# Performance work log

Hardware: AMD Instinct MI355X
Metric: run time of the kernel (lower is better)

Reference implementation:

```python
"""One inference step of a 1-layer hybrid streaming encoder (Hymba-style parallel head groups: differential attention + Griffin RG-LRU, then a squared-ReLU MLP).

Inputs:
  x_prompt   (BATCH, SEQ, D_MODEL)          first SEQ frames of BATCH new streams, positions 0..SEQ-1
  x_sample   (DEC_BATCH, DEC_SEQ, D_MODEL)  next DEC_SEQ frames of DEC_BATCH running streams, positions PAST_LEN..PAST_LEN+DEC_SEQ-1
  cache_k    (DEPTH, DEC_BATCH, PAST_LEN, N_KV_HEADS, 2*HEAD_DIM)  rotated keys [k1 | k2] of the cached frames
  cache_v    (DEPTH, DEC_BATCH, PAST_LEN, N_KV_HEADS, V_DIM)       values of the cached frames
  state_conv (DEPTH, DEC_BATCH, CONV_WIDTH-1, LRU_WIDTH)           last 3 inputs of the RG-LRU causal depthwise conv
  state_lru  (DEPTH, DEC_BATCH, LRU_WIDTH)                         RG-LRU hidden state h_{t-1}
  followed by the weights (leading DEPTH axis).

Returns the tuple
  (y_prompt (BATCH, SEQ, D_MODEL),
   y_sample (DEC_BATCH, DEC_SEQ, D_MODEL),
   k_prompt (DEPTH, BATCH, SEQ, N_KV_HEADS, 2*HEAD_DIM),
   v_prompt (DEPTH, BATCH, SEQ, N_KV_HEADS, V_DIM),
   conv_prompt (DEPTH, BATCH, CONV_WIDTH-1, LRU_WIDTH),
   lru_prompt (DEPTH, BATCH, LRU_WIDTH),
   k_sample (DEPTH, DEC_BATCH, DEC_SEQ, N_KV_HEADS, 2*HEAD_DIM),
   v_sample (DEPTH, DEC_BATCH, DEC_SEQ, N_KV_HEADS, V_DIM),
   conv_sample (DEPTH, DEC_BATCH, CONV_WIDTH-1, LRU_WIDTH),
   lru_sample (DEPTH, DEC_BATCH, LRU_WIDTH))
"""
import math
import jax, jax.numpy as jnp
from jax import lax

D_MODEL = 4096
BATCH = 4
SEQ = 4096
DEPTH = 1
DEC_BATCH = 32
DEC_SEQ = 64
PAST_LEN = 2048

CHUNK = 64
Q_BLOCK = 128
N_HEADS = 8
N_KV_HEADS = 4
GROUP = N_HEADS // N_KV_HEADS
HEAD_DIM = 128
V_DIM = 2 * HEAD_DIM
ATTN_WIDTH = N_HEADS * V_DIM
LRU_WIDTH = D_MODEL - ATTN_WIDTH
LRU_BLOCKS = 16
LRU_BLOCK = LRU_WIDTH // LRU_BLOCKS
CONV_WIDTH = 4
C_LRU = 8.0
ROT_DIM = HEAD_DIM // 4
ROPE_THETA = 500000.0
D_FF = 4 * D_MODEL
EPS = 1e-6
Q_COLS = N_HEADS * 2 * HEAD_DIM
K_COLS = N_KV_HEADS * 2 * HEAD_DIM
V_COLS = N_KV_HEADS * V_DIM
IN_COLS = Q_COLS + K_COLS + V_COLS + 2 * LRU_WIDTH


def lambda_init_fn(layer_idx):
    return 0.8 - 0.6 * math.exp(-0.3 * layer_idx)


def rms_norm(x, g):
    xf = x.astype(jnp.float32)
    y = xf * lax.rsqrt(jnp.mean(xf * xf, axis=-1, keepdims=True) + EPS)
    return (y * g.astype(jnp.float32)).astype(x.dtype)


def rope_partial(x, pos):
    half = ROT_DIM // 2
    T = x.shape[1]
    inv = ROPE_THETA ** (-jnp.arange(half, dtype=jnp.float32) / half)
    ang = pos.astype(jnp.float32)[:, None] * inv[None, :]
    bshape = (1, T) + (1,) * (x.ndim - 3) + (half,)
    cos = jnp.cos(ang).reshape(bshape)
    sin = jnp.sin(ang).reshape(bshape)
    xf = x.astype(jnp.float32)
    x1 = xf[..., :half]
    x2 = xf[..., half:ROT_DIM]
    out = jnp.concatenate([x1 * cos - x2 * sin, x2 * cos + x1 * sin, xf[..., ROT_DIM:]], axis=-1)
    return out.astype(x.dtype)


def diff_attention(q, k, v, q_pos, k_pos, lam):
    s = jnp.einsum('bqhgcd,bkhcd->bhgcqk', q, k).astype(jnp.float32) * (HEAD_DIM ** -0.5)
    chunk_end = (q_pos // CHUNK + 1) * CHUNK
    visible = k_pos[None, :] < chunk_end[:, None]
    s = jnp.where(visible, s, -1e30)
    p = jax.nn.softmax(s, axis=-1)
    a = p[:, :, :, 0] - lam * p[:, :, :, 1]
    return jnp.einsum('bhgqk,bkhe->bqhge', a.astype(v.dtype), v)


def prompt_attention(q, k, v, lam):
    B, T = q.shape[0], q.shape[1]
    nb = T // Q_BLOCK
    qb = q.reshape((B, nb, Q_BLOCK) + q.shape[2:]).swapaxes(0, 1)
    k_pos = jnp.arange(T)

    def one_block(args):
        q_i, i = args
        q_pos = i * Q_BLOCK + jnp.arange(Q_BLOCK)
        return diff_attention(q_i, k, v, q_pos, k_pos, lam)

    ob = lax.map(one_block, (qb, jnp.arange(nb)))
    return ob.swapaxes(0, 1).reshape((B, T) + ob.shape[3:])


def causal_conv(x, prev, w, b):
    T = x.shape[1]
    xp = jnp.concatenate([prev.astype(x.dtype), x], axis=1)
    acc = b.astype(x.dtype)
    for j in range(CONV_WIDTH):
        acc = acc + xp[:, j:j + T] * w[j]
    return acc, xp[:, -(CONV_WIDTH - 1):]


def rg_lru(x, h0, ga_w, ga_b, gx_w, gx_b, lru_lam):
    B, T, _ = x.shape
    xb = x.reshape(B, T, LRU_BLOCKS, LRU_BLOCK)
    r = jax.nn.sigmoid((jnp.einsum('btnc,ncd->btnd', xb, ga_w) + ga_b).astype(jnp.float32)).reshape(B, T, LRU_WIDTH)
    i = jax.nn.sigmoid((jnp.einsum('btnc,ncd->btnd', xb, gx_w) + gx_b).astype(jnp.float32)).reshape(B, T, LRU_WIDTH)
    log_a = -C_LRU * r * jax.nn.softplus(-lru_lam.astype(jnp.float32))
    a = jnp.exp(log_a)
    u = jnp.sqrt(-jnp.expm1(2.0 * log_a)) * (i * x.astype(jnp.float32))

    def step(h, au):
        a_t, u_t = au
        h = a_t * h + u_t
        return h, h

    hT, hs = lax.scan(step, h0.astype(jnp.float32), (a.swapaxes(0, 1), u.swapaxes(0, 1)))
    return hs.swapaxes(0, 1).astype(x.dtype), hT


def trunk_layer(x, pos, k_past, v_past, conv_prev, h0, lp, lam_init):
    (g_mix, w_in, conv_w, conv_b, ga_w, ga_b, gx_w, gx_b, lru_lam,
     lq1, lk1, lq2, lk2, subln_g, w_out, g_mlp, w_up, w_down) = lp
    B, T, _ = x.shape
    xn = rms_norm(x, g_mix)
    proj = xn @ w_in
    o1 = Q_COLS
    o2 = o1 + K_COLS
    o3 = o2 + V_COLS
    o4 = o3 + LRU_WIDTH
    q = rope_partial(proj[..., :o1].reshape(B, T, N_KV_HEADS, GROUP, 2, HEAD_DIM), pos)
    k = rope_partial(proj[..., o1:o2].reshape(B, T, N_KV_HEADS, 2, HEAD_DIM), pos)
    v = proj[..., o2:o3].reshape(B, T, N_KV_HEADS, V_DIM)
    xr = proj[..., o3:o4]
    gr = proj[..., o4:]
    f32 = jnp.float32
    lam = (jnp.exp(jnp.sum(lq1.astype(f32) * lk1.astype(f32)))
           - jnp.exp(jnp.sum(lq2.astype(f32) * lk2.astype(f32))) + lam_init)
    if k_past is None:
        o = prompt_attention(q, k, v, lam)
    else:
        P = k_past.shape[1]
        k_all = jnp.concatenate([k_past.reshape(B, P, N_KV_HEADS, 2, HEAD_DIM).astype(k.dtype), k], axis=1)
        v_all = jnp.concatenate([v_past.astype(v.dtype), v], axis=1)
        o = diff_attention(q, k_all, v_all, pos, jnp.arange(P + T), lam)
    o = (rms_norm(o, subln_g) * (1.0 - lam_init)).reshape(B, T, ATTN_WIDTH)
    xc, conv_state = causal_conv(xr, conv_prev, conv_w, conv_b)
    hs, hT = rg_lru(xc, h0, ga_w, ga_b, gx_w, gx_b, lru_lam)
    y_lru = hs * jax.nn.gelu(gr)
    h = x + jnp.concatenate([o, y_lru], axis=-1) @ w_out
    z = rms_norm(h, g_mlp) @ w_up
    h = h + jnp.square(jax.nn.relu(z)) @ w_down
    return h, k.reshape(B, T, N_KV_HEADS, 2 * HEAD_DIM), v, conv_state, hT.astype(x.dtype)


def setup_inputs(seed: int = 0) -> dict:
    key = jax.random.key(seed)
    ks = jax.random.split(key, 26)
    f32 = jnp.float32

    def nrm(k, shape, s):
        return jax.random.normal(k, shape, f32) * s

    u = jax.random.uniform(ks[14], (DEPTH, LRU_WIDTH), f32, 0.9, 0.999)
    a = u ** (1.0 / C_LRU)
    lru_lambda = jnp.log(a) - jnp.log1p(-a)
    return {
        'x_prompt': nrm(ks[0], (BATCH, SEQ, D_MODEL), 1.0),
        'x_sample': nrm(ks[1], (DEC_BATCH, DEC_SEQ, D_MODEL), 1.0),
        'cache_k': nrm(ks[2], (DEPTH, DEC_BATCH, PAST_LEN, N_KV_HEADS, 2 * HEAD_DIM), 1.0),
        'cache_v': nrm(ks[3], (DEPTH, DEC_BATCH, PAST_LEN, N_KV_HEADS, V_DIM), 1.0),
        'state_conv': nrm(ks[4], (DEPTH, DEC_BATCH, CONV_WIDTH - 1, LRU_WIDTH), 1.0),
        'state_lru': nrm(ks[5], (DEPTH, DEC_BATCH, LRU_WIDTH), 0.5),
        'norm_mix': 1.0 + nrm(ks[6], (DEPTH, D_MODEL), 0.02),
        'w_in': nrm(ks[7], (DEPTH, D_MODEL, IN_COLS), D_MODEL ** -0.5),
        'conv_w': nrm(ks[8], (DEPTH, CONV_WIDTH, LRU_WIDTH), CONV_WIDTH ** -0.5),
        'conv_b': nrm(ks[9], (DEPTH, LRU_WIDTH), 0.01),
        'gate_a_w': nrm(ks[10], (DEPTH, LRU_BLOCKS, LRU_BLOCK, LRU_BLOCK), LRU_BLOCK ** -0.5),
        'gate_a_b': nrm(ks[11], (DEPTH, LRU_BLOCKS, LRU_BLOCK), 0.01),
        'gate_x_w': nrm(ks[12], (DEPTH, LRU_BLOCKS, LRU_BLOCK, LRU_BLOCK), LRU_BLOCK ** -0.5),
        'gate_x_b': nrm(ks[13], (DEPTH, LRU_BLOCKS, LRU_BLOCK), 0.01),
        'lru_lambda': lru_lambda,
        'lambda_q1': nrm(ks[15], (DEPTH, HEAD_DIM), 0.1),
        'lambda_k1': nrm(ks[16], (DEPTH, HEAD_DIM), 0.1),
        'lambda_q2': nrm(ks[17], (DEPTH, HEAD_DIM), 0.1),
        'lambda_k2': nrm(ks[18], (DEPTH, HEAD_DIM), 0.1),
        'subln_g': 1.0 + nrm(ks[19], (DEPTH, V_DIM), 0.02),
        'w_out': nrm(ks[20], (DEPTH, ATTN_WIDTH + LRU_WIDTH, D_MODEL), (ATTN_WIDTH + LRU_WIDTH) ** -0.5),
        'norm_mlp': 1.0 + nrm(ks[21], (DEPTH, D_MODEL), 0.02),
        'w_up': nrm(ks[22], (DEPTH, D_MODEL, D_FF), D_MODEL ** -0.5),
        'w_down': nrm(ks[23], (DEPTH, D_FF, D_MODEL), D_FF ** -0.5),
        'norm_final': 1.0 + nrm(ks[24], (D_MODEL,), 0.02),
    }


def reference(x_prompt, x_sample, cache_k, cache_v, state_conv, state_lru,
              norm_mix, w_in, conv_w, conv_b, gate_a_w, gate_a_b, gate_x_w, gate_x_b,
              lru_lambda, lambda_q1, lambda_k1, lambda_q2, lambda_k2, subln_g,
              w_out, norm_mlp, w_up, w_down, norm_final):
    Bp, Tp, _ = x_prompt.shape
    Bs, Ts, _ = x_sample.shape
    P = cache_k.shape[2]
    pos_p = jnp.arange(Tp)
    pos_s = P + jnp.arange(Ts)
    hp = x_prompt
    hs = x_sample
    kp_l, vp_l, cp_l, lp_l = [], [], [], []
    ks_l, vs_l, cs_l, ls_l = [], [], [], []
    for l in range(DEPTH):
        lp = (norm_mix[l], w_in[l], conv_w[l], conv_b[l], gate_a_w[l], gate_a_b[l],
              gate_x_w[l], gate_x_b[l], lru_lambda[l], lambda_q1[l], lambda_k1[l],
              lambda_q2[l], lambda_k2[l], subln_g[l], w_out[l], norm_mlp[l], w_up[l], w_down[l])
        lam_init = lambda_init_fn(l)
        conv0 = jnp.zeros((Bp, CONV_WIDTH - 1, LRU_WIDTH), x_prompt.dtype)
        h0 = jnp.zeros((Bp, LRU_WIDTH), jnp.float32)
        hp, kp, vp, cp, lpr = trunk_layer(hp, pos_p, None, None, conv0, h0, lp, lam_init)
        hs, kn, vn, cn, lsn = trunk_layer(hs, pos_s, cache_k[l], cache_v[l], state_conv[l], state_lru[l], lp, lam_init)
        kp_l.append(kp); vp_l.append(vp); cp_l.append(cp); lp_l.append(lpr)
        ks_l.append(kn); vs_l.append(vn); cs_l.append(cn); ls_l.append(lsn)
    y_prompt = rms_norm(hp, norm_final)
    y_sample = rms_norm(hs, norm_final)
    k_prompt = jnp.stack(kp_l)
    v_prompt = jnp.stack(vp_l)
    conv_prompt = jnp.stack(cp_l)
    lru_prompt = jnp.stack(lp_l)
    k_sample = jnp.stack(ks_l)
    v_sample = jnp.stack(vs_l)
    conv_sample = jnp.stack(cs_l)
    lru_sample = jnp.stack(ls_l)
    return (y_prompt, y_sample, k_prompt, v_prompt, conv_prompt, lru_prompt,
            k_sample, v_sample, conv_sample, lru_sample)
```

## Files before the change

### kernel.hip

```cpp
#include <hip/hip_runtime.h>
#include <cstdio>
#include <cstdint>
namespace pg8 {
#define PG8_LAS __attribute__((address_space(3)))
typedef unsigned short bf16_t;
typedef short bf16x8 __attribute__((ext_vector_type(8)));
typedef float f32x4 __attribute__((ext_vector_type(4)));
typedef unsigned u32x4 __attribute__((ext_vector_type(4)));
constexpr int BM = 256, BK = 64, HALF = 128, HTB = HALF * BK * 2  , STAGE_BYTES = 8 * HTB, NXCD = 8, WGM = 8;

__host__ __device__ __forceinline__ int lds_byte(int r, int c) { const int st = (r >> 4) * 2 + (c >> 5), rr = r & 15, cc = c & 31, ob = rr * 64 + cc * 2; return st * 1024 + (ob ^ (((ob >> 9) & 1) << 5)); }
__host__ __device__ __forceinline__ void stage_rc(int b, int& R, int& C) { const int st = b / 1024, sb = b % 1024, swz = sb ^ (((sb >> 9) & 1) << 5); R = (st >> 1) * 16 + swz / 64; C = (st & 1) * 32 + (swz % 64) / 2; }
__host__ __device__ __forceinline__ int perm32(int rho) { const int n = rho >> 4, i = rho & 15; return 8 * (i >> 2) + 4 * n + (i & 3); }

struct Unit { int pm, pn; };
struct Gemm { const bf16_t* A; const bf16_t* Bt; int M, N, K; };

struct StaticOrder {
    int nM, nN, nwg, G, c;
    __host__ __device__ void init(int M, int N, int G_, int c_) { nM = M / BM; nN = N / BM; nwg = nM * nN; G = G_; c = c_; }
    __host__ __device__ bool next(int i, Unit& u) const {
        const long L = (long)i * G + c; if (L >= nwg) return false;
        int wgid = (int)L; { const int q = nwg / NXCD, r = nwg % NXCD, xcd = wgid % NXCD, off = wgid / NXCD; wgid = (xcd < r ? xcd * (q + 1) : r * (q + 1) + (xcd - r) * q) + off; }
        const int nig = WGM * nN, gid = wgid / nig, fm = gid * WGM, gsz = (nM - fm) < WGM ? (nM - fm) : WGM;
        u.pm = fm + ((wgid % nig) % gsz); u.pn = (wgid % nig) / gsz; return true;
    }
    __device__ __forceinline__ void a_ready(const Unit&) const {}
    __device__ __forceinline__ void done(const Unit&) const {}
};

__device__ __forceinline__ unsigned cvt_pk_bf16(float lo, float hi) { unsigned r; asm volatile("v_cvt_pk_bf16_f32 %0, %1, %2" : "=v"(r) : "v"(lo), "v"(hi)); return r; }
typedef float f32x2 __attribute__((ext_vector_type(2)));
template <class Epi, class Sched, bool ALIGN_EPI = false, bool SP2 = false>
__device__ __forceinline__ void gemm_phase(PG8_LAS unsigned char* lds, const Gemm g, const Sched& S, const Epi& E) {
    const int tid = threadIdx.x, wid = __builtin_amdgcn_readfirstlane(tid >> 6), lane = tid & 63, wr = wid >> 2, wc = wid & 3, fr = lane & 15, fq = lane >> 4;
    const int K = g.K, nt = K / BK;
    unsigned voffA[2], voffB[2];
#pragma unroll
    for (int i = 0; i < 2; ++i) { int R, C; stage_rc(tid * 16 + i * 8192, R, C); const int Rb = Epi::PERM ? ((R & ~31) + perm32(R & 31)) : R;
        voffA[i] = (unsigned)(R * K + C) * 2u; voffB[i] = (unsigned)(Rb * K + C) * 2u; }
    const size_t kstep = (size_t)(BK * 2);
    const size_t hstep = (size_t)HALF * K * 2;
    const size_t tstep = 2 * hstep;
    const unsigned ldsw = (unsigned)wid * 1024u;
    const int aoff = lds_byte(wr * 64 + fr, fq * 8), boff = lds_byte(wc * 32 + fr, fq * 8);
#define PG8_SA(b, h) (((b) * 2 + (h)) * HTB)
#define PG8_SB(b, h) ((4 + (b) * 2 + (h)) * HTB)
#define PG8_STAGE(bufoff, gbase, voff) do { _Pragma("unroll") for (int _i = 0; _i < 2; ++_i) \
        __builtin_amdgcn_global_load_lds((const unsigned*)((const char*)(gbase) + (voff)[_i]), (PG8_LAS unsigned*)(lds + (bufoff) + ldsw + _i * 8192), 16, 0, 0); } while (0)
#define PG8_LDA(dst, b, h) do { _Pragma("unroll") for (int m = 0; m < 4; ++m) _Pragma("unroll") for (int k = 0; k < 2; ++k) dst[m][k] = *(const PG8_LAS bf16x8*)(lds + PG8_SA(b, h) + aoff + m * 2048 + k * 1024); } while (0)
#define PG8_LDB(dst, b, h) do { _Pragma("unroll") for (int n = 0; n < 2; ++n) _Pragma("unroll") for (int k = 0; k < 2; ++k) dst[n][k] = *(const PG8_LAS bf16x8*)(lds + PG8_SB(b, h) + boff + n * 2048 + k * 1024); } while (0)
#define PG8_MMA(ai, bj, At, Bt) do { __builtin_amdgcn_s_setprio(1); _Pragma("unroll") for (int m = 0; m < 4; ++m) _Pragma("unroll") for (int n = 0; n < 2; ++n) _Pragma("unroll") for (int k = 0; k < 2; ++k) \
        acc[ai][bj][m][n] = __builtin_amdgcn_mfma_f32_16x16x32_bf16(Bt[n][k], At[m][k], acc[ai][bj][m][n], 0, 0, 0); __builtin_amdgcn_s_setprio(0); } while (0)
#define PG8_WAIT_V(n) asm volatile("s_waitcnt vmcnt(" #n ")" ::: "memory")
#define PG8_WAIT_L(n) asm volatile("s_waitcnt lgkmcnt(" #n ")" ::: "memory")
#define PG8_BAR __builtin_amdgcn_s_barrier()
#define PG8_SCHED __builtin_amdgcn_sched_barrier(0)
    Unit cur, nxt; int ui = 0;
    if (!S.next(0, cur)) return;
    f32x4 acc[2][2][4][2];
#pragma unroll
    for (int a = 0; a < 2; ++a)
#pragma unroll
        for (int b = 0; b < 2; ++b)
#pragma unroll
            for (int m = 0; m < 4; ++m)
#pragma unroll
                for (int n = 0; n < 2; ++n) acc[a][b][m][n] = (f32x4){0.f, 0.f, 0.f, 0.f};
    bf16x8 At[4][2], B0[2][2], B1[2][2];
    const char* cA = (const char*)g.A + (size_t)cur.pm * tstep; const char* cB = (const char*)g.Bt + (size_t)cur.pn * tstep;
    S.a_ready(cur);
    if constexpr (SP2) {
        PG8_STAGE(PG8_SB(0, 0), cB, voffB); PG8_STAGE(PG8_SB(0, 1), cB + hstep, voffB); PG8_STAGE(PG8_SA(0, 0), cA, voffA); PG8_STAGE(PG8_SA(0, 1), cA + hstep, voffA);
        if (wr == 1) PG8_BAR;
        PG8_WAIT_V(2); PG8_BAR;
        PG8_STAGE(PG8_SB(1, 0), cB + kstep, voffB); PG8_STAGE(PG8_SA(1, 0), cA + kstep, voffA); PG8_STAGE(PG8_SB(1, 1), cB + hstep + kstep, voffB);
        PG8_WAIT_V(6); PG8_BAR;
    } else {
        PG8_STAGE(PG8_SB(0, 0), cB, voffB); PG8_STAGE(PG8_SA(0, 0), cA, voffA); PG8_STAGE(PG8_SB(0, 1), cB + hstep, voffB); PG8_STAGE(PG8_SA(0, 1), cA + hstep, voffA);
        if (wr == 1) PG8_BAR;
        PG8_WAIT_V(4); PG8_BAR;
        PG8_STAGE(PG8_SB(1, 0), cB + kstep, voffB); PG8_STAGE(PG8_SA(1, 0), cA + kstep, voffA); PG8_STAGE(PG8_SB(1, 1), cB + hstep + kstep, voffB);
        PG8_WAIT_V(6); PG8_BAR;
    }
    for (;;) {
        const bool has_next = S.next(ui + 1, nxt);
        const char* nA = has_next ? (const char*)g.A + (size_t)nxt.pm * tstep : cA; const char* nB = has_next ? (const char*)g.Bt + (size_t)nxt.pn * tstep : cB;
        for (int t = 0; t < nt; t += 2) {
            const bool last = (t == nt - 2);
            const char* a1 = cA + (size_t)(t + 1) * kstep;
            const char* a2 = last ? nA : cA + (size_t)(t + 2) * kstep; const char* b2 = last ? nB : cB + (size_t)(t + 2) * kstep;
            const char* a3 = a2 + kstep; const char* b3 = b2 + kstep;
            if (last && has_next) S.a_ready(nxt);
            if constexpr (SP2) {
            PG8_LDB(B0, 0, 0); PG8_LDB(B1, 0, 1); PG8_SCHED; PG8_LDA(At, 0, 0); PG8_STAGE(PG8_SA(1, 1), a1 + hstep, voffA);
            PG8_WAIT_V(8); PG8_WAIT_L(0); PG8_BAR; PG8_MMA(0, 0, At, B0); PG8_MMA(0, 1, At, B1); PG8_BAR; PG8_SCHED;
            PG8_LDA(At, 0, 1); PG8_STAGE(PG8_SB(0, 0), b2, voffB); PG8_STAGE(PG8_SB(0, 1), b2 + hstep, voffB); PG8_STAGE(PG8_SA(0, 0), a2, voffA);
            PG8_WAIT_V(8); PG8_WAIT_L(0); PG8_BAR; PG8_MMA(1, 0, At, B0); PG8_MMA(1, 1, At, B1); PG8_BAR; PG8_SCHED;
            PG8_LDB(B0, 1, 0); PG8_LDB(B1, 1, 1); PG8_SCHED; PG8_LDA(At, 1, 0); PG8_STAGE(PG8_SA(0, 1), a2 + hstep, voffA);
            PG8_WAIT_V(8); PG8_WAIT_L(0); PG8_BAR; PG8_MMA(0, 0, At, B0); PG8_MMA(0, 1, At, B1); PG8_BAR; PG8_SCHED;
            PG8_LDA(At, 1, 1); PG8_STAGE(PG8_SB(1, 0), b3, voffB); PG8_STAGE(PG8_SB(1, 1), b3 + hstep, voffB); PG8_STAGE(PG8_SA(1, 0), a3, voffA);
            PG8_WAIT_V(8); PG8_WAIT_L(0); PG8_BAR; PG8_MMA(1, 0, At, B0); PG8_MMA(1, 1, At, B1); PG8_BAR; PG8_SCHED;
            } else {
            PG8_LDB(B0, 0, 0); PG8_SCHED; PG8_LDA(At, 0, 0); PG8_STAGE(PG8_SA(1, 1), a1 + hstep, voffA);
            PG8_WAIT_L(8); PG8_BAR; PG8_WAIT_L(0); PG8_MMA(0, 0, At, B0); PG8_BAR; PG8_SCHED;
            PG8_LDB(B1, 0, 1); PG8_STAGE(PG8_SB(0, 0), b2, voffB);
            PG8_BAR; PG8_WAIT_L(0); PG8_MMA(0, 1, At, B1); PG8_BAR;
            PG8_LDA(At, 0, 1); PG8_STAGE(PG8_SA(0, 0), a2, voffA);
            PG8_BAR; PG8_WAIT_L(0); PG8_MMA(1, 0, At, B0); PG8_BAR; PG8_SCHED;
            PG8_STAGE(PG8_SB(0, 1), b2 + hstep, voffB);
            PG8_WAIT_V(6); PG8_BAR; PG8_MMA(1, 1, At, B1); PG8_BAR;
            PG8_LDB(B0, 1, 0); PG8_SCHED; PG8_LDA(At, 1, 0); PG8_STAGE(PG8_SA(0, 1), a2 + hstep, voffA);
            PG8_WAIT_L(8); PG8_BAR; PG8_WAIT_L(0); PG8_MMA(0, 0, At, B0); PG8_BAR; PG8_SCHED;
            PG8_LDB(B1, 1, 1); PG8_STAGE(PG8_SB(1, 0), b3, voffB);
            PG8_BAR; PG8_WAIT_L(0); PG8_MMA(0, 1, At, B1); PG8_BAR;
            PG8_LDA(At, 1, 1); PG8_STAGE(PG8_SA(1, 0), a3, voffA);
            PG8_BAR; PG8_WAIT_L(0); PG8_MMA(1, 0, At, B0); PG8_BAR; PG8_SCHED;
            PG8_STAGE(PG8_SB(1, 1), b3 + hstep, voffB);
            PG8_WAIT_V(6); PG8_BAR; PG8_MMA(1, 1, At, B1); PG8_BAR;
            }
        }
        if constexpr (ALIGN_EPI) { if (wr == 0) PG8_BAR; }
        if constexpr (!Epi::AFTER_DRAIN) { E(acc, cur, wr, wc, fr, fq); S.done(cur); }
        if (!has_next) break;
#pragma unroll
        for (int a = 0; a < 2; ++a)
#pragma unroll
            for (int b = 0; b < 2; ++b)
#pragma unroll
                for (int m = 0; m < 4; ++m)
#pragma unroll
                    for (int n = 0; n < 2; ++n) acc[a][b][m][n] = (f32x4){0.f, 0.f, 0.f, 0.f};
        cur = nxt; cA = nA; cB = nB; ++ui;
        if constexpr (ALIGN_EPI) { if (wr == 1) PG8_BAR; }
    }
    PG8_WAIT_V(0);
    if constexpr (!ALIGN_EPI) { if (wr == 0) PG8_BAR; }
    PG8_BAR;
    if constexpr (Epi::AFTER_DRAIN) { E.fused(acc, cur, wr, wc, fr, fq, lds, wid, lane); S.done(cur); }
#undef PG8_SA
#undef PG8_SB
#undef PG8_STAGE
#undef PG8_LDA
#undef PG8_LDB
#undef PG8_MMA
#undef PG8_WAIT_V
#undef PG8_WAIT_L
#undef PG8_BAR
#undef PG8_SCHED
}
}
#ifndef PG8_SP2
#define PG8_SP2 true
#endif
#ifndef PG8_ALIGN
#define PG8_ALIGN true
#endif

constexpr int NWAVES = 8;
#ifndef MK_N_LAUNCHES
#define MK_N_LAUNCHES 7
#endif
constexpr int N_PHASES = 7;
constexpr int N_LAUNCHES = MK_N_LAUNCHES;

constexpr int D = 4096, MP = 16384, MS = 2048, M = MP + MS;
constexpr int TP = 4096, TS = 64, PAST = 2048, TKS = PAST + TS;
constexpr int NIN = 8192, DFF = 16384, LW = 2048;
constexpr float EPS = 1e-6f;
constexpr float QSCALE = 0.08838834764831845f * 1.4426950408889634f;
constexpr float LAM_INIT = 0.2f;
constexpr size_t O_Y = 0, O_KP = 75497472, O_VP = 92274688, O_CP = 109051904, O_LP = 109076480, O_KS = 109084672, O_VS = 111181824, O_CS = 113278976, O_LS = 113475584, O_END = 113541120;

constexpr size_t MiB = 1u << 20;
constexpr size_t WS_CTL = 0, CTL_ZERO_BYTES = 1 * MiB;
constexpr size_t WS_TAB = 1 * MiB;
constexpr size_t WS_GWT = 2 * MiB;
constexpr size_t WS_WIN = 4 * MiB, WS_WOUT = 68 * MiB, WS_WUP = 100 * MiB, WS_WDN = 228 * MiB;
constexpr size_t WS_HN = 356 * MiB;
constexpr size_t WS_Z = 500 * MiB;
constexpr size_t WS_XN = 500 * MiB;
constexpr size_t WS_QB = 644 * MiB;
constexpr size_t WS_KP = 716 * MiB;
constexpr size_t WS_KS = 748 * MiB;
constexpr size_t WS_VTP = 880 * MiB;
constexpr size_t WS_VTS = 912 * MiB;
constexpr size_t WS_XR = 1044 * MiB;
constexpr size_t WS_GG = 1116 * MiB;
constexpr size_t WS_END = 1188 * MiB;
constexpr int CW_TMO = 0, CW_CODE = 1, CW_QCTR = 64, CW_BAR = 4096, CW_RSS1 = 16384, CW_RSS2 = 36864;

constexpr int RING_BYTES = 131072, LDSCTL_OFF = RING_BYTES, MISC_OFF = LDSCTL_OFF + 320, LDS_BYTES = 147456;

#define GAS __attribute__((address_space(1)))
#define LAS __attribute__((address_space(3)))
typedef unsigned short bf16;
typedef unsigned v4u __attribute__((ext_vector_type(4)));
typedef unsigned v2u __attribute__((ext_vector_type(2)));
typedef float f32x4 __attribute__((ext_vector_type(4)));
typedef float f32x16 __attribute__((ext_vector_type(16)));
typedef short bf16x8 __attribute__((ext_vector_type(8)));
typedef GAS unsigned gu32;
#define RLX_AGENT __ATOMIC_RELAXED, __HIP_MEMORY_SCOPE_AGENT
#define LDS_WAIT() asm volatile("s_waitcnt lgkmcnt(0)" ::: "memory")
#define VM_WAIT() asm volatile("s_waitcnt vmcnt(0)" ::: "memory")
#define RAW_BAR() __builtin_amdgcn_s_barrier()
__device__ __forceinline__ unsigned f2bf(float f) { unsigned u = __builtin_bit_cast(unsigned, f); return (u + 0x7fffu + ((u >> 16) & 1u)) >> 16; }
__device__ __forceinline__ unsigned pk2(float lo, float hi) { return f2bf(lo) | (f2bf(hi) << 16); }
__device__ __forceinline__ float bf2f(unsigned short b) { return __builtin_bit_cast(float, (unsigned)b << 16); }
__device__ __forceinline__ float wave_sum(float v) {
#pragma unroll
    for (int o = 1; o < 64; o <<= 1) v += __shfl_xor(v, o);
    return v;
}

#define XB_TMO      128
#define XB_XCNT(j)  (256  + 64 * (j))
#define XB_XSUB(j)  (1280 + 64 * (j))
#define XB_XGEN(j)  (2304 + 64 * (j))
#define XB_TOP      3328
#define XB_TOPGEN   3392
#define XCD_BAR_WORDS 3456
#define XB_SPIN_CAP (1u << 18)

__device__ __forceinline__ unsigned xb_ld(unsigned* p)              { return __hip_atomic_load(p, __ATOMIC_RELAXED, __HIP_MEMORY_SCOPE_AGENT); }
__device__ __forceinline__ unsigned xb_add(unsigned* p, unsigned v) { return __hip_atomic_fetch_add(p, v, __ATOMIC_RELAXED, __HIP_MEMORY_SCOPE_AGENT); }
__device__ __forceinline__ unsigned xb_xcc_id() { return (unsigned)__builtin_amdgcn_s_getreg((3 << 11) | 20) & 0xFu; }
#define XB_SPIN(cond, bar) do { unsigned _sp = 0; while (cond) { __builtin_amdgcn_s_sleep(1); \
    if ((++_sp & 255u) == 0u) { if (xb_ld(&(bar)[XB_TMO])) break; if (_sp > XB_SPIN_CAP) { atomicAdd(&(bar)[XB_TMO], 1u); break; } } } } while (0)

struct XcdBarrier {
    unsigned* bar; unsigned x;
    volatile LAS unsigned* st;
};

__device__ __forceinline__ XcdBarrier xcd_barrier_post(unsigned* bar, volatile LAS unsigned* st) {
    XcdBarrier b; b.bar = bar; b.x = xb_xcc_id(); b.st = st;
    if (threadIdx.x == 0) (void)xb_add(&bar[XB_XCNT(b.x)], 1u);
    return b;
}
__device__ __forceinline__ void xcd_barrier_complete(unsigned* bar, unsigned x, unsigned& nloc, unsigned& nx) {
    const unsigned G = gridDim.x * gridDim.y * gridDim.z;
    unsigned sum, cnt, mine, sp = 0u;
    for (;;) {
        sum = 0u; cnt = 0u; mine = 0u;
#pragma unroll
        for (unsigned j = 0; j < 16; ++j) { const unsigned c = xb_ld(&bar[XB_XCNT(j)]); sum += c; cnt += (c > 0u) ? 1u : 0u; mine = (j == x) ? c : mine; }
        if (sum == G) break;
        __builtin_amdgcn_s_sleep(1);
        if ((++sp & 255u) == 0u) { if (xb_ld(&bar[XB_TMO])) break; if (sp > XB_SPIN_CAP) { atomicAdd(&bar[XB_TMO], 1u); break; } }
    }
    nloc = mine > 0u ? mine : 1u; nx = cnt > 0u ? cnt : 1u;
}

__device__ __forceinline__ void xcd_barrier(const XcdBarrier& b) {
    asm volatile("s_waitcnt vmcnt(0)" ::: "memory");
    __syncthreads();
    if (threadIdx.x == 0) {
        unsigned* bar = b.bar;
        __builtin_amdgcn_s_waitcnt(0);
        unsigned nloc = b.st[0], nx = b.st[1];
        if (nloc == 0u) { xcd_barrier_complete(bar, b.x, nloc, nx); b.st[0] = nloc; b.st[1] = nx; }
        const unsigned old = xb_add(&bar[XB_XSUB(b.x)], 1u);
        const unsigned gen = old / nloc;
        if (old + 1u == (gen + 1u) * nloc) {
            __builtin_amdgcn_fence(__ATOMIC_RELEASE, "agent");
            asm volatile("s_waitcnt vmcnt(0)" ::: "memory");
            const unsigned og = xb_add(&bar[XB_TOP], 1u);
            const unsigned tg = og / nx;
            if (og + 1u == (tg + 1u) * nx) xb_add(&bar[XB_TOPGEN], 1u);
            else XB_SPIN(xb_ld(&bar[XB_TOPGEN]) == tg, bar);
            __builtin_amdgcn_fence(__ATOMIC_ACQUIRE, "agent");
            xb_add(&bar[XB_XGEN(b.x)], 1u);
            asm volatile("s_waitcnt vmcnt(0)" ::: "memory");
        } else {
            XB_SPIN(xb_ld(&bar[XB_XGEN(b.x)]) == gen, bar);
            __builtin_amdgcn_fence(__ATOMIC_ACQUIRE, "agent");
            asm volatile("s_waitcnt vmcnt(0)" ::: "memory");
        }
    }
    __syncthreads();
}

struct Args { const float* in[25]; float* out; unsigned char* ws; int ph_lo, ph_hi; };

namespace pg8 {
struct EpiProj {
    static constexpr bool PERM = true, AFTER_DRAIN = false;
    bf16_t *QB, *KP, *KS, *VTP, *VTS, *XR, *GG; float* out; const float* tab;
    __device__ __forceinline__ void operator()(const f32x4 (&acc)[2][2][4][2], const Unit& u, int wr, int wc, int fr, int fq) const {
        const int pn = u.pn; const bool prompt = u.pm < 64;
        const int rbase = u.pm * BM + wr * 64 + fr, cbase = wc * 32 + 8 * fq;
#pragma unroll
        for (int ai = 0; ai < 2; ++ai)
#pragma unroll
            for (int m = 0; m < 4; ++m) {
                const int r = rbase + ai * HALF + m * 16;
                f32x4 v[2][2];
#pragma unroll
                for (int bj = 0; bj < 2; ++bj)
#pragma unroll
                    for (int n = 0; n < 2; ++n) v[bj][n] = acc[ai][bj][m][n];
                if (pn < 12) {
                    if (wc == 0) {
                        const int pos = prompt ? (r & 4095) : (PAST + (r & 63));
                        const float* tc = tab + pos * 16 + 8 * (fq & 1);
#pragma unroll
                        for (int n = 0; n < 2; ++n) {
                            const f32x4 cs = *(const f32x4*)(tc + 4 * n), sn = *(const f32x4*)(tc + 65536 + 4 * n);
#pragma unroll
                            for (int bj = 0; bj < 2; ++bj) {
                                const f32x4 x = v[bj][n]; f32x4 p;
#pragma unroll
                                for (int i = 0; i < 4; ++i) p[i] = __shfl_xor(x[i], 32);
                                v[bj][n] = (fq < 2) ? (x * cs - p * sn) : (x * cs + p * sn);
                            }
                        }
                    }
                    if (pn < 8) {
                        bf16_t* dst = QB + (size_t)r * 2048 + pn * 256 + cbase;
#pragma unroll
                        for (int bj = 0; bj < 2; ++bj) { const f32x4 a = v[bj][0] * QSCALE, b = v[bj][1] * QSCALE; u32x4 w; w.x = cvt_pk_bf16(a[0], a[1]); w.y = cvt_pk_bf16(a[2], a[3]); w.z = cvt_pk_bf16(b[0], b[1]); w.w = cvt_pk_bf16(b[2], b[3]);
                            *(u32x4*)(dst + bj * HALF) = w; }
                    } else {
                        const int kvh = pn - 8;
                        float* fo = out + (prompt ? (O_KP + (size_t)r * 1024) : (O_KS + (size_t)(r - MP) * 1024)) + kvh * 256 + cbase;
                        bf16_t* dst = (prompt ? (KP + (size_t)r * 1024) : (KS + ((size_t)((r - MP) >> 6) * TKS + PAST + (r & 63)) * 1024)) + kvh * 256 + cbase;
#pragma unroll
                        for (int bj = 0; bj < 2; ++bj) { const f32x4 a = v[bj][0], b = v[bj][1]; *(f32x4*)(fo + bj * HALF) = a; *(f32x4*)(fo + bj * HALF + 4) = b;
                            u32x4 w; w.x = cvt_pk_bf16(a[0], a[1]); w.y = cvt_pk_bf16(a[2], a[3]); w.z = cvt_pk_bf16(b[0], b[1]); w.w = cvt_pk_bf16(b[2], b[3]); *(u32x4*)(dst + bj * HALF) = w; }
                    }
                } else if (pn < 16) {
                    const int kvh = pn - 12;
                    float* fo = out + (prompt ? (O_VP + (size_t)r * 1024) : (O_VS + (size_t)(r - MP) * 1024)) + kvh * 256 + cbase;
                    bf16_t* vt; size_t ldv;
                    if (prompt) { vt = VTP + ((size_t)((r >> 12) * 4 + kvh) * 256) * TP + (r & 4095); ldv = TP; }
                    else { vt = VTS + ((size_t)(((r - MP) >> 6) * 4 + kvh) * 256) * TKS + PAST + (r & 63); ldv = TKS; }
#pragma unroll
                    for (int bj = 0; bj < 2; ++bj) { const f32x4 a = v[bj][0], b = v[bj][1]; *(f32x4*)(fo + bj * HALF) = a; *(f32x4*)(fo + bj * HALF + 4) = b;
                        bf16_t* vp = vt + (size_t)(bj * HALF + cbase) * ldv;
#pragma unroll
                        for (int i = 0; i < 4; ++i) { vp[(size_t)i * ldv] = (bf16_t)f2bf(a[i]); vp[(size_t)(4 + i) * ldv] = (bf16_t)f2bf(b[i]); } }
                } else if (pn < 24) {
                    bf16_t* dst = XR + (size_t)r * 2048 + (pn - 16) * 256 + cbase;
#pragma unroll
                    for (int bj = 0; bj < 2; ++bj) { const f32x4 a = v[bj][0], b = v[bj][1]; u32x4 w; w.x = cvt_pk_bf16(a[0], a[1]); w.y = cvt_pk_bf16(a[2], a[3]); w.z = cvt_pk_bf16(b[0], b[1]); w.w = cvt_pk_bf16(b[2], b[3]);
                        *(u32x4*)(dst + bj * HALF) = w; }
                } else {
                    bf16_t* dst = GG + (size_t)r * 2048 + (pn - 24) * 256 + cbase;
#pragma unroll
                    for (int bj = 0; bj < 2; ++bj) { f32x4 a = v[bj][0], b = v[bj][1];
#pragma unroll
                        for (int i = 0; i < 4; ++i) { { const float x = a[i], y = 1.5957691216f * (x + 0.044715f * x * x * x); a[i] = x / (1.0f + __expf(-y)); }
                                                      { const float x = b[i], y = 1.5957691216f * (x + 0.044715f * x * x * x); b[i] = x / (1.0f + __expf(-y)); } }
                        u32x4 w; w.x = cvt_pk_bf16(a[0], a[1]); w.y = cvt_pk_bf16(a[2], a[3]); w.z = cvt_pk_bf16(b[0], b[1]); w.w = cvt_pk_bf16(b[2], b[3]); *(u32x4*)(dst + bj * HALF) = w; }
                }
            }
    }
};
struct EpiRes1 {
    static constexpr bool PERM = true, AFTER_DRAIN = false;
    const float *xp, *xs; float* hout; bf16_t* HN; float* rss;
    __device__ __forceinline__ void operator()(const f32x4 (&acc)[2][2][4][2], const Unit& u, int wr, int wc, int fr, int fq) const {
        const int rbase = u.pm * BM + wr * 64 + fr, col0 = u.pn * BM + wc * 32 + 8 * fq; const bool prompt = u.pm < 64;
#pragma unroll
        for (int ai = 0; ai < 2; ++ai)
#pragma unroll
            for (int m = 0; m < 4; ++m) {
                const int r = rbase + ai * HALF + m * 16;
                const float* xr = (prompt ? xp + (size_t)r * D : xs + (size_t)(r - MP) * D) + col0;
                float* ho = hout + (size_t)r * D + col0; bf16_t* hb = HN + (size_t)r * D + col0; float ss = 0.f;
#pragma unroll
                for (int bj = 0; bj < 2; ++bj) { const f32x4 a = acc[ai][bj][m][0] + *(const f32x4*)(xr + bj * HALF), b = acc[ai][bj][m][1] + *(const f32x4*)(xr + bj * HALF + 4);
                    *(f32x4*)(ho + bj * HALF) = a; *(f32x4*)(ho + bj * HALF + 4) = b;
                    ss += (a[0] * a[0] + a[1] * a[1]) + (a[2] * a[2] + a[3] * a[3]) + (b[0] * b[0] + b[1] * b[1]) + (b[2] * b[2] + b[3] * b[3]);
                    u32x4 w; w.x = cvt_pk_bf16(a[0], a[1]); w.y = cvt_pk_bf16(a[2], a[3]); w.z = cvt_pk_bf16(b[0], b[1]); w.w = cvt_pk_bf16(b[2], b[3]); *(u32x4*)(hb + bj * HALF) = w; }
                ss += __shfl_xor(ss, 16); ss += __shfl_xor(ss, 32);
                if (fq == 0) atomicAdd(rss + r, ss);
            }
    }
};
struct EpiUp {
    static constexpr bool PERM = true, AFTER_DRAIN = false;
    bf16_t* Z; const float* rss;
    __device__ __forceinline__ void operator()(const f32x4 (&acc)[2][2][4][2], const Unit& u, int wr, int wc, int fr, int fq) const {
        const int rbase = u.pm * BM + wr * 64 + fr, col0 = u.pn * BM + wc * 32 + 8 * fq;
#pragma unroll
        for (int ai = 0; ai < 2; ++ai)
#pragma unroll
            for (int m = 0; m < 4; ++m) {
                const int r = rbase + ai * HALF + m * 16;
                const float sc = 1.0f / sqrtf(rss[r] * (1.0f / D) + EPS);
                bf16_t* dst = Z + (size_t)r * DFF + col0;
#pragma unroll
                for (int bj = 0; bj < 2; ++bj) { f32x4 a = acc[ai][bj][m][0], b = acc[ai][bj][m][1];
#pragma unroll
                    for (int i = 0; i < 4; ++i) { const float x = fmaxf(a[i], 0.f) * sc, y = fmaxf(b[i], 0.f) * sc; a[i] = x * x; b[i] = y * y; }
                    u32x4 w; w.x = cvt_pk_bf16(a[0], a[1]); w.y = cvt_pk_bf16(a[2], a[3]); w.z = cvt_pk_bf16(b[0], b[1]); w.w = cvt_pk_bf16(b[2], b[3]); *(u32x4*)(dst + bj * HALF) = w; }
            }
    }
};
struct EpiDown {
    static constexpr bool PERM = true, AFTER_DRAIN = false;
    float* h; float* rss;
    __device__ __forceinline__ void operator()(const f32x4 (&acc)[2][2][4][2], const Unit& u, int wr, int wc, int fr, int fq) const {
        const int rbase = u.pm * BM + wr * 64 + fr, col0 = u.pn * BM + wc * 32 + 8 * fq;
#pragma unroll
        for (int ai = 0; ai < 2; ++ai)
#pragma unroll
            for (int m = 0; m < 4; ++m) {
                const int r = rbase + ai * HALF + m * 16;
                float* ho = h + (size_t)r * D + col0; float ss = 0.f;
#pragma unroll
                for (int bj = 0; bj < 2; ++bj) { const f32x4 a = acc[ai][bj][m][0] + *(const f32x4*)(ho + bj * HALF), b = acc[ai][bj][m][1] + *(const f32x4*)(ho + bj * HALF + 4);
                    *(f32x4*)(ho + bj * HALF) = a; *(f32x4*)(ho + bj * HALF + 4) = b;
                    ss += (a[0] * a[0] + a[1] * a[1]) + (a[2] * a[2] + a[3] * a[3]) + (b[0] * b[0] + b[1] * b[1]) + (b[2] * b[2] + b[3] * b[3]); }
                ss += __shfl_xor(ss, 16); ss += __shfl_xor(ss, 32);
                if (fq == 0) atomicAdd(rss + r, ss);
            }
    }
};
}

__device__ __forceinline__ void tr_item(const float* W, int ldw, bf16* WT, size_t ldt, LAS float* scr, int k0, int n0, int lane, const float* kscale) {
#pragma unroll 8
    for (int i = 0; i < 32; ++i) { const int kk = 2 * i + (lane >> 5); float v = W[(size_t)(k0 + kk) * ldw + n0 + (lane & 31)]; if (kscale) v *= kscale[k0 + kk]; scr[kk * 33 + (lane & 31)] = v; }
    LDS_WAIT(); asm volatile("" ::: "memory");
    const int c = lane & 7;
#pragma unroll
    for (int j = 0; j < 4; ++j) { const int n = (lane >> 3) + 8 * j; const LAS float* s = scr + (8 * c) * 33 + n;
        v4u o; o.x = pk2(s[0 * 33], s[1 * 33]); o.y = pk2(s[2 * 33], s[3 * 33]); o.z = pk2(s[4 * 33], s[5 * 33]); o.w = pk2(s[6 * 33], s[7 * 33]);
        *(GAS v4u*)(WT + (size_t)(n0 + n) * ldt + k0 + 8 * c) = o; }
    LDS_WAIT(); asm volatile("" ::: "memory");
}
__device__ __forceinline__ void tr_matrix_item(const float* W, int K, int N, int ldw, bf16* WT, size_t ldt, LAS float* scr, int item, int lane, const float* kscale) {
    const int nblk = N / 32, kb = item / nblk, nb = item % nblk; (void)K;
    tr_item(W, ldw, WT, ldt, scr, 64 * kb, 32 * nb, lane, kscale);
}
__device__ __forceinline__ void rope_entry(int idx, float* tab) {
    const float invt[16] = {1.0f, 0.44036659598350525f, 0.1939227432012558f, 0.08539710193872452f, 0.03760603070259094f, 0.016560440883040428f, 0.007292664609849453f, 0.0032114461064338684f,
                            0.0014142135623842478f, 0.0006227724370546639f, 0.00027424818836152554f, 0.00012076973507646471f, 5.3182957344688475e-05f, 2.34199997066753e-05f, 1.0313385246263351e-05f, 4.541670477919979e-06f};
    const int pos = idx >> 4, j = idx & 15;
    float inv = invt[0];
#pragma unroll
    for (int k = 1; k < 16; ++k) inv = (j == k) ? invt[k] : inv;
    const float angf = (float)pos * inv;
    const double x = (double)angf, q = __builtin_rint(x * 0.63661977236758134308), r = __builtin_fma(-q, 1.57079632679489661923, x) - q * 6.123233995736766e-17, r2 = r * r;
    double s = r2 * (1.0 / 6227020800.0) - 1.0 / 39916800.0; s = s * r2 + 1.0 / 362880.0; s = s * r2 - 1.0 / 5040.0; s = s * r2 + 1.0 / 120.0; s = s * r2 - 1.0 / 6.0; s = s * r2 * r + r;
    double c = r2 * (1.0 / 87178291200.0) - 1.0 / 479001600.0; c = c * r2 + 1.0 / 3628800.0; c = c * r2 - 1.0 / 40320.0; c = c * r2 + 1.0 / 720.0; c = c * r2 - 1.0 / 24.0; c = c * r2 + 0.5; c = 1.0 - c * r2;
    const int qi = ((int)q) & 3;
    const double sn = (qi == 0) ? s : (qi == 1) ? c : (qi == 2) ? -s : -c, cs = (qi == 0) ? c : (qi == 1) ? -s : (qi == 2) ? -c : s;
    tab[idx] = (float)cs; tab[65536 + idx] = (float)sn;
}

namespace att {
#ifndef ATT_SCHED_BETA
#define ATT_SCHED_BETA
#endif
constexpr int KT_BYTES = 32768, STAGE = 65536;
struct Unit { const bf16* Kb; const bf16* Vt; int ldv, ntiles, qrow0, kvh; };
__device__ __forceinline__ void attn_unit(LAS unsigned char* lds, const Unit& U, const bf16* QB, bf16* CAT, const float* subg, float lam) {
    const int tid = threadIdx.x, lane = tid & 63, wid = __builtin_amdgcn_readfirstlane(tid >> 6);
    const int g = wid >> 2, c = (wid >> 1) & 1, qs = wid & 1, ql = lane & 31, h = lane >> 5;
    const int qrow = U.qrow0 + qs * 32 + ql;
    bf16x8 qf[8];
    { const bf16* qp = QB + (size_t)qrow * 2048 + (U.kvh * 2 + g) * 256 + c * 128 + 8 * h;
#pragma unroll
      for (int ks = 0; ks < 8; ++ks) qf[ks] = *(const GAS bf16x8*)(qp + 16 * ks); }
    const int kr = tid >> 5, kcc = (tid & 31) ^ (kr & 15);
    const bf16* ksrc = U.Kb + (size_t)kr * 1024 + kcc * 8;
    const int ve = tid >> 3, vcc = (tid & 7) ^ ((ve >> 1) & 7);
    const bf16* vsrc = U.Vt + (size_t)ve * U.ldv + vcc * 8;
    const size_t vstep = (size_t)64 * U.ldv;
#define ATT_ISSUE(t, st) do { const bf16* kp_ = ksrc + (size_t)(t) * 65536; const bf16* vp_ = vsrc + (size_t)(t) * 64; \
        _Pragma("unroll") for (int j_ = 0; j_ < 4; ++j_) __builtin_amdgcn_global_load_lds((const unsigned*)(kp_ + (size_t)j_ * 16384), (LAS unsigned*)(lds + (st) * STAGE + wid * 1024 + j_ * 8192), 16, 0, 0); \
        _Pragma("unroll") for (int j_ = 0; j_ < 4; ++j_) __builtin_amdgcn_global_load_lds((const unsigned*)(vp_ + j_ * vstep), (LAS unsigned*)(lds + (st) * STAGE + KT_BYTES + wid * 1024 + j_ * 8192), 16, 0, 0); } while (0)
    const int kap = (ql & 0x13) | ((ql & 4) << 1) | ((ql & 8) >> 1);
    const int kbase = kap * 512 + c * 256, ky = 16 * ((kap & 15) ^ h);
    const int vbase = ql * 128, vy = 16 * (((ql >> 1) & 7) ^ h);
    f32x16 O[8];
#pragma unroll
    for (int e = 0; e < 8; ++e)
#pragma unroll
        for (int i = 0; i < 16; ++i) O[e][i] = 0.f;
    float mrun = -__builtin_inff(), lrun = 0.f;
    ATT_ISSUE(0, 0);
    VM_WAIT(); RAW_BAR();
    const int nt = U.ntiles;
    for (int t = 0; t < nt; ++t) {
        const int st = t & 1;
        if (t + 1 < nt) ATT_ISSUE(t + 1, st ^ 1);
        const LAS unsigned char* kt = lds + st * STAGE + kbase;
        const LAS unsigned char* vt = lds + st * STAGE + KT_BYTES + vbase;
#pragma unroll
        for (int beta = 0; beta < 2; ++beta) {
            f32x16 S;
#pragma unroll
            for (int i = 0; i < 16; ++i) S[i] = 0.f;
#pragma unroll
            for (int ks = 0; ks < 8; ++ks) { const bf16x8 kf = *(const LAS bf16x8*)(kt + beta * 16384 + ((32 * ks) ^ ky)); S = __builtin_amdgcn_mfma_f32_32x32x16_bf16(kf, qf[ks], S, 0, 0, 0); }
            float mx = S[0];
#pragma unroll
            for (int i = 1; i < 16; ++i) mx = fmaxf(mx, S[i]);
            mx = fmaxf(mx, __shfl_xor(mx, 32));
            if (__any(mx > mrun + 8.0f)) {
                const float mn = fmaxf(mrun, mx), al = __builtin_amdgcn_exp2f(mrun - mn); mrun = mn; lrun *= al;
#pragma unroll
                for (int e = 0; e < 8; ++e) O[e] = O[e] * al;
            }
            float ps = 0.f; unsigned pw[8];
#pragma unroll
            for (int i = 0; i < 16; i += 2) { const float p0 = __builtin_amdgcn_exp2f(S[i] - mrun), p1 = __builtin_amdgcn_exp2f(S[i + 1] - mrun); ps += p0 + p1; pw[i >> 1] = pk2(p0, p1); }
            lrun += ps;
            bf16x8 pb[2];
#pragma unroll
            for (int j = 0; j < 2; ++j) { v4u w; w.x = pw[4 * j]; w.y = pw[4 * j + 1]; w.z = pw[4 * j + 2]; w.w = pw[4 * j + 3]; pb[j] = __builtin_bit_cast(bf16x8, w); }
#pragma unroll
            for (int e = 0; e < 8; ++e)
#pragma unroll
                for (int j = 0; j < 2; ++j) { const bf16x8 vf = *(const LAS bf16x8*)(vt + e * 4096 + ((32 * (2 * beta + j)) ^ vy)); O[e] = __builtin_amdgcn_mfma_f32_32x32x16_bf16(vf, pb[j], O[e], 0, 0, 0); }
            ATT_SCHED_BETA;
        }
        VM_WAIT(); RAW_BAR();
    }
#undef ATT_ISSUE
    lrun += __shfl_xor(lrun, 32);
    const float inv = 1.0f / lrun;
    LAS float* X = (LAS float*)(lds + (g * 2 + qs) * 32768);
    if (c == 1) {
#pragma unroll
        for (int e = 0; e < 8; ++e)
#pragma unroll
            for (int i = 0; i < 16; ++i) X[(e * 16 + i) * 64 + lane] = O[e][i] * inv;
    }
    LDS_WAIT(); RAW_BAR();
    if (c == 0) {
        float ss = 0.f;
#pragma unroll
        for (int e = 0; e < 8; ++e) {
#pragma unroll
            for (int i = 0; i < 16; ++i) { const float o = O[e][i] * inv - lam * X[(e * 16 + i) * 64 + lane]; O[e][i] = o; ss += o * o; }
            asm volatile("" : "+v"(ss) :: "memory"); }
        ss += __shfl_xor(ss, 32);
        const float rs = (1.0f - LAM_INIT) / sqrtf(ss * (1.0f / 256.0f) + EPS);
        bf16* orow = CAT + (size_t)qrow * D + (U.kvh * 2 + g) * 256 + 4 * h;
#pragma unroll
        for (int e = 0; e < 8; ++e) {
#pragma unroll
            for (int i4 = 0; i4 < 4; ++i4) { const int e0 = 32 * e + 8 * i4; const f32x4 gv = *(const f32x4*)(subg + e0 + 4 * h);
                v2u w; w.x = pk2(O[e][4 * i4] * rs * gv[0], O[e][4 * i4 + 1] * rs * gv[1]); w.y = pk2(O[e][4 * i4 + 2] * rs * gv[2], O[e][4 * i4 + 3] * rs * gv[3]);
                *(GAS v2u*)(orow + e0) = w; }
            asm volatile("" ::: "memory"); }
    }
    LDS_WAIT(); RAW_BAR();
}
}

namespace lru {
constexpr int XP_OFF = 0, XC_OFF = 34816, XCB_OFF = 67584, CR_OFF = 84992, SEG_OFF = 88064, HC_OFF = 92160, XCB_PITCH = 272;
__device__ __forceinline__ float sigm(float x) { return 1.0f / (1.0f + expf(-x)); }
__device__ __forceinline__ void lru_unit(LAS unsigned char* lds, int row0, int T, int n, const float* cprev, const float* h0, float* conv_out, float* h_out,
                                         const bf16* XR, const bf16* GG, bf16* CAT, const bf16* GWT, const float* conv_w, const float* conv_b, const float* ga_b, const float* gx_b, const float* lam) {
    const int tid = threadIdx.x, lane = tid & 63, wid = __builtin_amdgcn_readfirstlane(tid >> 6);
    const int ch = tid & 127, rg = __builtin_amdgcn_readfirstlane(tid >> 7), gch = n * 128 + ch;
    LAS float* XP = (LAS float*)(lds + XP_OFF); LAS float* XC = (LAS float*)(lds + XC_OFF); LAS unsigned char* XCB = lds + XCB_OFF;
    LAS float* CR = (LAS float*)(lds + CR_OFF); LAS float* SEG = (LAS float*)(lds + SEG_OFF); LAS float* HC = (LAS float*)(lds + HC_OFF);
    const float w0 = conv_w[gch], w1 = conv_w[2048 + gch], w2 = conv_w[4096 + gch], w3 = conv_w[6144 + gch], cb = conv_b[gch];
    const int cha = 16 * wid + (lane & 15), g4 = lane >> 4;
    const float ba = ga_b[n * 128 + cha], bx = gx_b[n * 128 + cha], sp = log1pf(expf(-lam[n * 128 + cha]));
    bf16x8 bfr[2][4];
#pragma unroll
    for (int gt = 0; gt < 2; ++gt)
#pragma unroll
        for (int ks = 0; ks < 4; ++ks) bfr[gt][ks] = *(const GAS bf16x8*)(GWT + ((size_t)(n * 256 + gt * 128 + cha)) * 128 + 32 * ks + 8 * g4);
    if (rg == 0) HC[ch] = h0 ? h0[gch] : 0.f;
    if (tid < 384) CR[tid] = cprev ? cprev[(tid >> 7) * 2048 + gch] : 0.f;
    LDS_WAIT(); RAW_BAR();
    float hlast = 0.f;
    const int nch = T / 64;
    for (int cs = 0; cs < nch; ++cs) {
        const int t0 = row0 + cs * 64;
        if (tid < 384) XP[tid] = CR[(cs & 1) * 384 + tid];
#pragma unroll
        for (int jj = 0; jj < 2; ++jj) { const int q = tid + 512 * jj, r = q >> 4, k = q & 15;
            const v4u raw = *(const GAS v4u*)(XR + (size_t)(t0 + r) * 2048 + n * 128 + 8 * k);
            f32x4 a, b; a[0] = __builtin_bit_cast(float, raw.x << 16); a[1] = __builtin_bit_cast(float, raw.x & 0xffff0000u); a[2] = __builtin_bit_cast(float, raw.y << 16); a[3] = __builtin_bit_cast(float, raw.y & 0xffff0000u);
            b[0] = __builtin_bit_cast(float, raw.z << 16); b[1] = __builtin_bit_cast(float, raw.z & 0xffff0000u); b[2] = __builtin_bit_cast(float, raw.w << 16); b[3] = __builtin_bit_cast(float, raw.w & 0xffff0000u);
            *(LAS f32x4*)(XP + (3 + r) * 128 + 8 * k) = a; *(LAS f32x4*)(XP + (3 + r) * 128 + 8 * k + 4) = b;
            if (r >= 61) { LAS float* cr = CR + ((cs + 1) & 1) * 384 + (r - 61) * 128 + 8 * k; *(LAS f32x4*)cr = a; *(LAS f32x4*)(cr + 4) = b; } }
        LDS_WAIT(); RAW_BAR();
        { float a0 = XP[(16 * rg) * 128 + ch], a1 = XP[(16 * rg + 1) * 128 + ch], a2 = XP[(16 * rg + 2) * 128 + ch];
#pragma unroll
          for (int i = 0; i < 16; ++i) { const int r = 16 * rg + i; const float a3 = XP[(r + 3) * 128 + ch];
              float xc = cb + a0 * w0; xc += a1 * w1; xc += a2 * w2; xc += a3 * w3;
              XC[r * 128 + ch] = xc; *(LAS unsigned short*)(XCB + r * XCB_PITCH + 2 * ch) = (unsigned short)f2bf(xc); a0 = a1; a1 = a2; a2 = a3; } }
        LDS_WAIT(); RAW_BAR();
        pg8::f32x4 acc[4][2];
#pragma unroll
        for (int rb = 0; rb < 4; ++rb) { acc[rb][0] = (pg8::f32x4){0.f, 0.f, 0.f, 0.f}; acc[rb][1] = (pg8::f32x4){0.f, 0.f, 0.f, 0.f};
#pragma unroll
            for (int ks = 0; ks < 4; ++ks) { const bf16x8 af = *(const LAS bf16x8*)(XCB + (16 * rb + (lane & 15)) * XCB_PITCH + (32 * ks + 8 * g4) * 2);
                acc[rb][0] = __builtin_amdgcn_mfma_f32_16x16x32_bf16(af, bfr[0][ks], acc[rb][0], 0, 0, 0); acc[rb][1] = __builtin_amdgcn_mfma_f32_16x16x32_bf16(af, bfr[1][ks], acc[rb][1], 0, 0, 0); } }
#pragma unroll
        for (int rb = 0; rb < 4; ++rb)
#pragma unroll
            for (int i = 0; i < 4; ++i) { const int t = 16 * rb + 4 * g4 + i;
                const float r = sigm(acc[rb][0][i] + ba), ig = sigm(acc[rb][1][i] + bx), la = -8.0f * r * sp, a = expf(la), mult = sqrtf(-expm1f(2.0f * la));
                const float xc = XC[t * 128 + cha]; XP[t * 128 + cha] = a; XC[t * 128 + cha] = mult * (ig * xc); }
        LDS_WAIT(); RAW_BAR();
        { float H = 0.f, P = 1.f;
#pragma unroll
          for (int i = 0; i < 16; ++i) { const int r = 16 * rg + i; const float a = XP[r * 128 + ch], u = XC[r * 128 + ch]; H = a * H + u; P *= a; XC[r * 128 + ch] = H; XP[r * 128 + ch] = P; }
          SEG[(rg * 128 + ch) * 2] = P; SEG[(rg * 128 + ch) * 2 + 1] = H; }
        LDS_WAIT(); RAW_BAR();
        { float hin = HC[ch];
          for (int s = 0; s < rg; ++s) hin = SEG[(s * 128 + ch) * 2] * hin + SEG[(s * 128 + ch) * 2 + 1];
          const bf16* gp = GG + (size_t)(t0 + 16 * rg) * 2048 + n * 128 + ch; bf16* op = CAT + (size_t)(t0 + 16 * rg) * D + 2048 + n * 128 + ch;
          float hh = 0.f;
#pragma unroll
          for (int i = 0; i < 16; ++i) { const int r = 16 * rg + i; hh = XC[r * 128 + ch] + XP[r * 128 + ch] * hin; const float gv = bf2f(gp[(size_t)i * 2048]); op[(size_t)i * D] = (bf16)f2bf(hh * gv); }
          hlast = hh; }
        LDS_WAIT(); RAW_BAR();
        if (rg == 3) HC[ch] = hlast;
    }
    LDS_WAIT(); RAW_BAR();
    if (rg == 3) h_out[gch] = hlast;
    if (tid < 384) conv_out[(tid >> 7) * 2048 + gch] = CR[(nch & 1) * 384 + tid];
    LDS_WAIT(); RAW_BAR();
}
}

__global__ void __launch_bounds__(NWAVES * 64, 2) mega_fwd(Args args) {
    extern __shared__ __attribute__((aligned(16))) unsigned char lds_raw[];
    LAS unsigned char* lds = (LAS unsigned char*)lds_raw;
    volatile LAS unsigned* MISC = (volatile LAS unsigned*)(lds + MISC_OFF);
    const int tid = threadIdx.x, lane = tid & 63, wave = __builtin_amdgcn_readfirstlane(tid >> 6);
    const int G = gridDim.x, bx = blockIdx.x;
    const int vcu = (G % 8 == 0) ? (bx % 8) * (G / 8) + bx / 8 : bx;
    unsigned char* ws = args.ws;
    gu32* ctl = (gu32*)(ws + WS_CTL);
    float* out = args.out;
    const float* x_prompt = args.in[0]; const float* x_sample = args.in[1]; const float* cache_k = args.in[2]; const float* cache_v = args.in[3];
    const float* state_conv = args.in[4]; const float* state_lru = args.in[5]; const float* norm_mix = args.in[6]; const float* w_in = args.in[7];
    const float* conv_w = args.in[8]; const float* conv_b = args.in[9]; const float* gate_a_w = args.in[10]; const float* gate_a_b = args.in[11];
    const float* gate_x_w = args.in[12]; const float* gate_x_b = args.in[13]; const float* lru_lambda = args.in[14];
    const float* lq1 = args.in[15]; const float* lk1 = args.in[16]; const float* lq2 = args.in[17]; const float* lk2 = args.in[18]; const float* subln_g = args.in[19];
    const float* w_out = args.in[20]; const float* norm_mlp = args.in[21]; const float* w_up = args.in[22]; const float* w_down = args.in[23]; const float* norm_final = args.in[24];
    bf16* WIN = (bf16*)(ws + WS_WIN); bf16* WOUT = (bf16*)(ws + WS_WOUT); bf16* WUP = (bf16*)(ws + WS_WUP); bf16* WDN = (bf16*)(ws + WS_WDN);
    bf16* HN = (bf16*)(ws + WS_HN); bf16* Z = (bf16*)(ws + WS_Z); bf16* XN = (bf16*)(ws + WS_XN); bf16* CAT = XN; bf16* QB = (bf16*)(ws + WS_QB);
    bf16* KP = (bf16*)(ws + WS_KP); bf16* KS = (bf16*)(ws + WS_KS); bf16* VTP = (bf16*)(ws + WS_VTP); bf16* VTS = (bf16*)(ws + WS_VTS);
    bf16* XR = (bf16*)(ws + WS_XR); bf16* GG = (bf16*)(ws + WS_GG); bf16* GWT = (bf16*)(ws + WS_GWT); float* TAB = (float*)(ws + WS_TAB);
    float* RSS1 = (float*)(ws + WS_CTL) + CW_RSS1; float* RSS2 = (float*)(ws + WS_CTL) + CW_RSS2;

    for (int u = tid; u < (LDS_BYTES - LDSCTL_OFF) / 4; u += NWAVES * 64) ((LAS unsigned*)(lds + LDSCTL_OFF))[u] = 0u;
    __syncthreads();
    XcdBarrier bar; bar.bar = (unsigned*)(ctl + CW_BAR); bar.x = 0; bar.st = nullptr;
    if (N_LAUNCHES == 1) bar = xcd_barrier_post((unsigned*)(ctl + CW_BAR), MISC + 8);
#define GRID_BAR() do { if (N_LAUNCHES == 1) xcd_barrier(bar); } while (0)
    const int lo = args.ph_lo, hi = args.ph_hi;
#ifndef PH_MASK
#define PH_MASK 0x7f
#endif
#define IN(k) (((PH_MASK >> (k)) & 1) && lo <= (k) && (k) < hi)
#define BOTH(k) (IN(k) && IN((k) + 1))

    if (IN(0)) {
        LAS float* scr = (LAS float*)(lds + wave * 16384);
        const int gw = vcu * NWAVES + wave, NGW = G * NWAVES;
        constexpr int I_IN = 64 * 256, I_OUT = 64 * 128, I_UP = 64 * 512, I_DN = 256 * 128, I_CV = 128 * 256, I_GW = 32 * 8;
        constexpr int NITEMS = I_IN + I_OUT + I_UP + I_DN + I_CV + I_GW;
        for (int it = gw; it < NITEMS; it += NGW) {
            int r = it;
            if (r < I_IN) { tr_matrix_item(w_in, D, NIN, NIN, WIN, D, scr, r, lane, nullptr); continue; } r -= I_IN;
            if (r < I_OUT) { tr_matrix_item(w_out, D, D, D, WOUT, D, scr, r, lane, nullptr); continue; } r -= I_OUT;
            if (r < I_UP) { tr_matrix_item(w_up, D, DFF, DFF, WUP, D, scr, r, lane, norm_mlp); continue; } r -= I_UP;
            if (r < I_DN) { tr_matrix_item(w_down, DFF, D, D, WDN, DFF, scr, r, lane, nullptr); continue; } r -= I_DN;
            if (r < I_CV) { const int sl = r >> 8, sb = sl >> 2, kvh = sl & 3;
                tr_matrix_item(cache_v + (size_t)sb * PAST * 1024 + kvh * 256, PAST, 256, 1024, VTS + (size_t)sl * 256 * TKS, TKS, scr, r & 255, lane, nullptr); continue; } r -= I_CV;
            { const int gi = r >> 3, gt = gi >> 4, nb = gi & 15;
              tr_matrix_item((gt ? gate_x_w : gate_a_w) + (size_t)nb * 16384, 128, 128, 128, GWT + (size_t)(nb * 256 + gt * 128) * 128, 128, scr, r & 7, lane, nullptr); }
        }
        for (int m = gw; m < M; m += NGW) {
            const GAS f32x4* xr = (const GAS f32x4*)(m < MP ? x_prompt + (size_t)m * D : x_sample + (size_t)(m - MP) * D) + lane;
            f32x4 v[16]; float s = 0.f;
#pragma unroll
            for (int j = 0; j < 16; ++j) { v[j] = xr[64 * j]; s += (v[j][0] * v[j][0] + v[j][1] * v[j][1]) + (v[j][2] * v[j][2] + v[j][3] * v[j][3]); }
            const float rstd = 1.0f / sqrtf(wave_sum(s) * (1.0f / D) + EPS);
            GAS v2u* o8 = (GAS v2u*)(XN + (size_t)m * D) + lane;
#pragma unroll
            for (int j = 0; j < 16; ++j) { const f32x4 gv = ((const GAS f32x4*)norm_mix)[lane + 64 * j]; v2u w; w.x = pk2(v[j][0] * rstd * gv[0], v[j][1] * rstd * gv[1]); w.y = pk2(v[j][2] * rstd * gv[2], v[j][3] * rstd * gv[3]); o8[64 * j] = w; }
        }
        for (int rr = gw; rr < 32 * PAST; rr += NGW) {
            const int sb = rr >> 11, t = rr & 2047;
            const GAS f32x4* src = (const GAS f32x4*)(cache_k + (size_t)rr * 1024); GAS v4u* dst = (GAS v4u*)(KS + ((size_t)sb * TKS + t) * 1024);
#pragma unroll
            for (int j = 0; j < 2; ++j) { const f32x4 a = src[j * 128 + lane * 2], b = src[j * 128 + lane * 2 + 1]; v4u w; w.x = pk2(a[0], a[1]); w.y = pk2(a[2], a[3]); w.z = pk2(b[0], b[1]); w.w = pk2(b[2], b[3]); dst[j * 64 + lane] = w; }
        }
        for (int jb = gw; jb < 1024; jb += NGW) rope_entry(jb * 64 + lane, TAB);
        if (BOTH(0)) GRID_BAR();
    }

    if (IN(1)) {
        pg8::Gemm g{XN, WIN, M, NIN, D}; pg8::StaticOrder S; S.init(M, NIN, G, bx);
        pg8::EpiProj E{QB, KP, KS, VTP, VTS, XR, GG, out, TAB};
        pg8::gemm_phase<pg8::EpiProj, pg8::StaticOrder, PG8_ALIGN, PG8_SP2>(lds, g, S, E);
        if (BOTH(1)) GRID_BAR();
    }

    if (IN(2)) {
#ifndef P2_NO_LRU
        for (int u = bx; u < 64 + 512; u += G) {
            if (u < 64) { const int b = u >> 4, n = u & 15;
                lru::lru_unit(lds, b * TP, TP, n, nullptr, nullptr, out + O_CP + (size_t)b * 3 * LW, out + O_LP + (size_t)b * LW, XR, GG, CAT, GWT, conv_w, conv_b, gate_a_b, gate_x_b, lru_lambda);
            } else { const int v = u - 64, sb = v >> 4, n = v & 15;
                lru::lru_unit(lds, MP + sb * TS, TS, n, state_conv + (size_t)sb * 3 * LW, state_lru + (size_t)sb * LW, out + O_CS + (size_t)sb * 3 * LW, out + O_LS + (size_t)sb * LW, XR, GG, CAT, GWT, conv_w, conv_b, gate_a_b, gate_x_b, lru_lambda);
            }
        }
#endif
#ifndef P2_NO_ATT
        float lam;
        { const float d1 = wave_sum(lq1[lane] * lk1[lane] + lq1[lane + 64] * lk1[lane + 64]), d2 = wave_sum(lq2[lane] * lk2[lane] + lq2[lane + 64] * lk2[lane + 64]); lam = expf(d1) - expf(d2) + LAM_INIT; }
        for (;;) {
            if (tid == 0) MISC[16] = __hip_atomic_fetch_add((unsigned*)(ctl + CW_QCTR), 1u, RLX_AGENT);
            LDS_WAIT(); RAW_BAR();
            const int idx = (int)MISC[16];
            LDS_WAIT(); RAW_BAR();
            if (idx >= 1152) break;
            att::Unit U;
            int pu = -1, su = -1;
            if (idx < 496) pu = idx; else if (idx < 624) su = idx - 496; else pu = idx - 128;
            if (su >= 0) { const int sb = su >> 2, kvh = su & 3; U.Kb = KS + (size_t)sb * TKS * 1024 + kvh * 256; U.Vt = VTS + (size_t)(sb * 4 + kvh) * 256 * TKS; U.ldv = TKS; U.ntiles = TKS / 64; U.qrow0 = MP + sb * TS; U.kvh = kvh; }
            else { const int qc = 63 - (pu >> 4), bk = pu & 15, b = bk >> 2, kvh = bk & 3; U.Kb = KP + (size_t)b * TP * 1024 + kvh * 256; U.Vt = VTP + (size_t)(b * 4 + kvh) * 256 * TP; U.ldv = TP; U.ntiles = qc + 1; U.qrow0 = b * TP + qc * 64; U.kvh = kvh; }
            att::attn_unit(lds, U, QB, CAT, subln_g, lam);
        }
#endif
        if (BOTH(2)) GRID_BAR();
    }

    if (IN(3)) {
        pg8::Gemm g{CAT, WOUT, M, D, D}; pg8::StaticOrder S; S.init(M, D, G, bx);
        pg8::EpiRes1 E{x_prompt, x_sample, out + O_Y, HN, RSS1};
        pg8::gemm_phase<pg8::EpiRes1, pg8::StaticOrder, PG8_ALIGN, PG8_SP2>(lds, g, S, E);
        if (BOTH(3)) GRID_BAR();
    }

    if (IN(4)) {
        pg8::Gemm g{HN, WUP, M, DFF, D}; pg8::StaticOrder S; S.init(M, DFF, G, bx);
        pg8::EpiUp E{Z, RSS1};
        pg8::gemm_phase<pg8::EpiUp, pg8::StaticOrder, PG8_ALIGN, PG8_SP2>(lds, g, S, E);
        if (BOTH(4)) GRID_BAR();
    }

    if (IN(5)) {
        pg8::Gemm g{Z, WDN, M, D, DFF}; pg8::StaticOrder S; S.init(M, D, G, bx);
        pg8::EpiDown E{out + O_Y, RSS2};
        pg8::gemm_phase<pg8::EpiDown, pg8::StaticOrder, PG8_ALIGN, PG8_SP2>(lds, g, S, E);
        if (BOTH(5)) GRID_BAR();
    }

    if (IN(6)) {
        const int gw = vcu * NWAVES + wave, NGW = G * NWAVES;
        for (int m = gw; m < M; m += NGW) {
            GAS f32x4* yr = (GAS f32x4*)(out + O_Y + (size_t)m * D) + lane;
            const float rstd = 1.0f / sqrtf(RSS2[m] * (1.0f / D) + EPS);
#pragma unroll
            for (int j = 0; j < 16; ++j) { const f32x4 gv = ((const GAS f32x4*)norm_final)[lane + 64 * j]; yr[64 * j] = yr[64 * j] * rstd * gv; }
        }
    }
#undef IN
#undef BOTH
#undef GRID_BAR
}

extern "C" void kernel_launch(void* const* d_in, const int* in_sizes, int n_in, void* d_out, int out_size, void* d_ws, size_t ws_size, hipStream_t stream) {
    static int grid = 0;
    if (grid == 0) {
        if (n_in != 25 || in_sizes[0] != MP * D || (size_t)out_size != O_END || ws_size < WS_END) { fprintf(stderr, "kernel_launch: unexpected shapes (n_in %d, in0 %d, out %d, ws %zu); nothing launched\n", n_in, n_in > 0 ? in_sizes[0] : -1, out_size, ws_size); grid = -1; return; }
        int dev = 0, cus = 0, per_cu = 0;
        if (hipGetDevice(&dev) != hipSuccess || hipDeviceGetAttribute(&cus, hipDeviceAttributeMultiprocessorCount, dev) != hipSuccess) { grid = -1; return; }
        if (hipFuncSetAttribute((const void*)mega_fwd, hipFuncAttributeMaxDynamicSharedMemorySize, LDS_BYTES) != hipSuccess) { fprintf(stderr, "kernel_launch: hipFuncSetAttribute failed\n"); grid = -1; return; }
        if (hipOccupancyMaxActiveBlocksPerMultiprocessor(&per_cu, (const void*)mega_fwd, NWAVES * 64, LDS_BYTES) != hipSuccess || per_cu < 1) { fprintf(stderr, "kernel_launch: occupancy query reports %d workgroups per CU\n", per_cu); }
        (void)hipGetLastError();
        grid = cus;
    }
    if (grid < 0) return;
    if (hipMemsetAsync((char*)d_ws + WS_CTL, 0, CTL_ZERO_BYTES, stream) != hipSuccess) return;
    Args a{};
    for (int i = 0; i < 25; ++i) a.in[i] = (const float*)d_in[i];
    a.out = (float*)d_out; a.ws = (unsigned char*)d_ws;
    for (int li = 0; li < N_LAUNCHES; ++li) {
        a.ph_lo = (N_LAUNCHES == 1) ? 0 : li; a.ph_hi = (N_LAUNCHES == 1) ? N_PHASES : li + 1;
        hipLaunchKernelGGL(mega_fwd, dim3(grid), dim3(NWAVES * 64), LDS_BYTES, stream, a);
        const hipError_t le = hipPeekAtLastError();
        if (le != hipSuccess) { fprintf(stderr, "kernel_launch: launch %d failed: %s\n", li, hipGetErrorName(le)); break; }
    }
}
```

Baseline: 7.670 ms.

## Fuse all phases into one persistent launch and restructure MLP epilogues

Switches from seven launches to a single persistent launch that uses grid barriers, which removes launch gaps between phases. The residual stream is now kept in bf16 instead of f32, the RMS scale of the MLP input is folded into the down-projection epilogue, and the sample rows of the down GEMM are split along K into partial sums. A new final-norm phase uses counter-based dataflow signalling instead of a grid barrier. Smaller changes move the w_down transpose into idle CUs during the out-projection, change the attention Q-fragment register/LDS split, vectorise tr_item loads, and add XCD-aware GEMM grouping; these add precision risk and hard-code a 256-CU device.

Result: faster. 6.788 ms (-11.5%).

```diff
diff --git a/kernel.hip b/kernel.hip
--- a/kernel.hip
+++ b/kernel.hip
@@ -1,6 +1,15 @@
 #include <hip/hip_runtime.h>
 #include <cstdio>
 #include <cstdint>
+#ifndef PG8_WGM_XCD
+#define PG8_WGM_XCD 1
+#endif
+#ifndef PG8_SUB9
+#define PG8_SUB9 9
+#endif
+#ifndef PG8_SUB8
+#define PG8_SUB8 8
+#endif
 namespace pg8 {
 #define PG8_LAS __attribute__((address_space(3)))
 typedef unsigned short bf16_t;
@@ -14,15 +23,15 @@
 __host__ __device__ __forceinline__ int perm32(int rho) { const int n = rho >> 4, i = rho & 15; return 8 * (i >> 2) + 4 * n + (i & 3); }
 
 struct Unit { int pm, pn; };
-struct Gemm { const bf16_t* A; const bf16_t* Bt; int M, N, K; };
+struct Gemm { const bf16_t* A; const bf16_t* Bt; int M, N, K, ld; };
 
 struct StaticOrder {
-    int nM, nN, nwg, G, c;
-    __host__ __device__ void init(int M, int N, int G_, int c_) { nM = M / BM; nN = N / BM; nwg = nM * nN; G = G_; c = c_; }
+    int nM, nN, nwg, G, c, wgm;
+    __host__ __device__ void init(int M, int N, int G_, int c_) { nM = M / BM; nN = N / BM; nwg = nM * nN; G = G_; c = c_; wgm = (PG8_WGM_XCD && nM % NXCD == 0) ? nM / NXCD : WGM; if (PG8_WGM_XCD && nM % NXCD == 0 && nM / NXCD == 9) wgm = PG8_SUB9; if (PG8_WGM_XCD && nM % NXCD == 0 && nM / NXCD == 8) wgm = PG8_SUB8; }
     __host__ __device__ bool next(int i, Unit& u) const {
         const long L = (long)i * G + c; if (L >= nwg) return false;
         int wgid = (int)L; { const int q = nwg / NXCD, r = nwg % NXCD, xcd = wgid % NXCD, off = wgid / NXCD; wgid = (xcd < r ? xcd * (q + 1) : r * (q + 1) + (xcd - r) * q) + off; }
-        const int nig = WGM * nN, gid = wgid / nig, fm = gid * WGM, gsz = (nM - fm) < WGM ? (nM - fm) : WGM;
+        const int nig = wgm * nN, gid = wgid / nig, fm = gid * wgm, gsz = (nM - fm) < wgm ? (nM - fm) : wgm;
         u.pm = fm + ((wgid % nig) % gsz); u.pn = (wgid % nig) / gsz; return true;
     }
     __device__ __forceinline__ void a_ready(const Unit&) const {}
@@ -34,7 +43,7 @@
 template <class Epi, class Sched, bool ALIGN_EPI = false, bool SP2 = false>
 __device__ __forceinline__ void gemm_phase(PG8_LAS unsigned char* lds, const Gemm g, const Sched& S, const Epi& E) {
     const int tid = threadIdx.x, wid = __builtin_amdgcn_readfirstlane(tid >> 6), lane = tid & 63, wr = wid >> 2, wc = wid & 3, fr = lane & 15, fq = lane >> 4;
-    const int K = g.K, nt = K / BK;
+    const int K = g.ld, nt = g.K / BK;
     unsigned voffA[2], voffB[2];
 #pragma unroll
     for (int i = 0; i < 2; ++i) { int R, C; stage_rc(tid * 16 + i * 8192, R, C); const int Rb = Epi::PERM ? ((R & ~31) + perm32(R & 31)) : R;
@@ -50,8 +59,25 @@
         __builtin_amdgcn_global_load_lds((const unsigned*)((const char*)(gbase) + (voff)[_i]), (PG8_LAS unsigned*)(lds + (bufoff) + ldsw + _i * 8192), 16, 0, 0); } while (0)
 #define PG8_LDA(dst, b, h) do { _Pragma("unroll") for (int m = 0; m < 4; ++m) _Pragma("unroll") for (int k = 0; k < 2; ++k) dst[m][k] = *(const PG8_LAS bf16x8*)(lds + PG8_SA(b, h) + aoff + m * 2048 + k * 1024); } while (0)
 #define PG8_LDB(dst, b, h) do { _Pragma("unroll") for (int n = 0; n < 2; ++n) _Pragma("unroll") for (int k = 0; k < 2; ++k) dst[n][k] = *(const PG8_LAS bf16x8*)(lds + PG8_SB(b, h) + boff + n * 2048 + k * 1024); } while (0)
+#ifndef PG8_MMA_ORDER
+#define PG8_MMA_ORDER 0
+#endif
+#if PG8_MMA_ORDER == 0
 #define PG8_MMA(ai, bj, At, Bt) do { __builtin_amdgcn_s_setprio(1); _Pragma("unroll") for (int m = 0; m < 4; ++m) _Pragma("unroll") for (int n = 0; n < 2; ++n) _Pragma("unroll") for (int k = 0; k < 2; ++k) \
         acc[ai][bj][m][n] = __builtin_amdgcn_mfma_f32_16x16x32_bf16(Bt[n][k], At[m][k], acc[ai][bj][m][n], 0, 0, 0); __builtin_amdgcn_s_setprio(0); } while (0)
+#elif PG8_MMA_ORDER == 1
+#define PG8_MMA(ai, bj, At, Bt) do { __builtin_amdgcn_s_setprio(1); _Pragma("unroll") for (int k = 0; k < 2; ++k) _Pragma("unroll") for (int n = 0; n < 2; ++n) _Pragma("unroll") for (int m = 0; m < 4; ++m) \
+        acc[ai][bj][m][n] = __builtin_amdgcn_mfma_f32_16x16x32_bf16(Bt[n][k], At[m][k], acc[ai][bj][m][n], 0, 0, 0); __builtin_amdgcn_s_setprio(0); } while (0)
+#elif PG8_MMA_ORDER == 3
+#define PG8_MMA(ai, bj, At, Bt) do { __builtin_amdgcn_s_setprio(1); _Pragma("unroll") for (int n = 0; n < 2; ++n) _Pragma("unroll") for (int m = 0; m < 4; ++m) _Pragma("unroll") for (int k = 0; k < 2; ++k) \
+        acc[ai][bj][m][n] = __builtin_amdgcn_mfma_f32_16x16x32_bf16(Bt[n][k], At[m][k], acc[ai][bj][m][n], 0, 0, 0); __builtin_amdgcn_s_setprio(0); } while (0)
+#elif PG8_MMA_ORDER == 4
+#define PG8_MMA(ai, bj, At, Bt) do { _Pragma("unroll") for (int m = 0; m < 4; ++m) _Pragma("unroll") for (int n = 0; n < 2; ++n) _Pragma("unroll") for (int k = 0; k < 2; ++k) \
+        acc[ai][bj][m][n] = __builtin_amdgcn_mfma_f32_16x16x32_bf16(Bt[n][k], At[m][k], acc[ai][bj][m][n], 0, 0, 0); } while (0)
+#else
+#define PG8_MMA(ai, bj, At, Bt) do { __builtin_amdgcn_s_setprio(1); _Pragma("unroll") for (int k = 0; k < 2; ++k) _Pragma("unroll") for (int m = 0; m < 4; ++m) _Pragma("unroll") for (int n = 0; n < 2; ++n) \
+        acc[ai][bj][m][n] = __builtin_amdgcn_mfma_f32_16x16x32_bf16(Bt[n][k], At[m][k], acc[ai][bj][m][n], 0, 0, 0); __builtin_amdgcn_s_setprio(0); } while (0)
+#endif
 #define PG8_WAIT_V(n) asm volatile("s_waitcnt vmcnt(" #n ")" ::: "memory")
 #define PG8_WAIT_L(n) asm volatile("s_waitcnt lgkmcnt(" #n ")" ::: "memory")
 #define PG8_BAR __builtin_amdgcn_s_barrier()
@@ -159,7 +185,7 @@
 
 constexpr int NWAVES = 8;
 #ifndef MK_N_LAUNCHES
-#define MK_N_LAUNCHES 7
+#define MK_N_LAUNCHES 1
 #endif
 constexpr int N_PHASES = 7;
 constexpr int N_LAUNCHES = MK_N_LAUNCHES;
@@ -187,11 +213,15 @@
 constexpr size_t WS_VTS = 912 * MiB;
 constexpr size_t WS_XR = 1044 * MiB;
 constexpr size_t WS_GG = 1116 * MiB;
+constexpr size_t WS_SP = 1080 * MiB;
 constexpr size_t WS_END = 1188 * MiB;
-constexpr int CW_TMO = 0, CW_CODE = 1, CW_QCTR = 64, CW_BAR = 4096, CW_RSS1 = 16384, CW_RSS2 = 36864;
-
-constexpr int RING_BYTES = 131072, LDSCTL_OFF = RING_BYTES, MISC_OFF = LDSCTL_OFF + 320, LDS_BYTES = 147456;
-
+constexpr int CW_TMO = 0, CW_CODE = 1, CW_QCTR = 64  , CW_BAR = 4096, CW_P6 = 8192  , CW_RSS1 = 16384  ;
+
+constexpr int RING_BYTES = 131072, LDSCTL_OFF = RING_BYTES, MISC_OFF = LDSCTL_OFF + 320, LDSCTL_BYTES = 1024, QX_OFF = LDSCTL_OFF + LDSCTL_BYTES  , SUBG_OFF = QX_OFF + 16384  , LDS_BYTES = 151552;
+
+#ifndef XHALF_PERMLANE
+#define XHALF_PERMLANE 1
+#endif
 #define GAS __attribute__((address_space(1)))
 #define LAS __attribute__((address_space(3)))
 typedef unsigned short bf16;
@@ -207,6 +237,17 @@
 #define RAW_BAR() __builtin_amdgcn_s_barrier()
 __device__ __forceinline__ unsigned f2bf(float f) { unsigned u = __builtin_bit_cast(unsigned, f); return (u + 0x7fffu + ((u >> 16) & 1u)) >> 16; }
 __device__ __forceinline__ unsigned pk2(float lo, float hi) { return f2bf(lo) | (f2bf(hi) << 16); }
+typedef __bf16 hwbf16x2 __attribute__((ext_vector_type(2)));
+typedef float f32x2v __attribute__((ext_vector_type(2)));
+__device__ __forceinline__ unsigned cvt2bf(float lo, float hi) { const f32x2v v = {lo, hi}; return __builtin_bit_cast(unsigned, __builtin_convertvector(v, hwbf16x2)); }
+__device__ __forceinline__ float xhalf_max(float v) {
+#if XHALF_PERMLANE
+    const unsigned u = __builtin_bit_cast(unsigned, v); const auto r = __builtin_amdgcn_permlane32_swap(u, u, false, false);
+    return fmaxf(__builtin_bit_cast(float, r[0]), __builtin_bit_cast(float, r[1]));
+#else
+    return fmaxf(v, __shfl_xor(v, 32));
+#endif
+}
 __device__ __forceinline__ float bf2f(unsigned short b) { return __builtin_bit_cast(float, (unsigned)b << 16); }
 __device__ __forceinline__ float wave_sum(float v) {
 #pragma unroll
@@ -282,7 +323,7 @@
     __syncthreads();
 }
 
-struct Args { const float* in[25]; float* out; unsigned char* ws; int ph_lo, ph_hi; };
+struct Args { const float* in[25]; float* out; unsigned char* ws; int ph_lo, ph_hi, qslot, variant; };
 
 namespace pg8 {
 struct EpiProj {
@@ -360,7 +401,7 @@
 };
 struct EpiRes1 {
     static constexpr bool PERM = true, AFTER_DRAIN = false;
-    const float *xp, *xs; float* hout; bf16_t* HN; float* rss;
+    const float *xp, *xs; bf16_t* HN; float* rss;
     __device__ __forceinline__ void operator()(const f32x4 (&acc)[2][2][4][2], const Unit& u, int wr, int wc, int fr, int fq) const {
         const int rbase = u.pm * BM + wr * 64 + fr, col0 = u.pn * BM + wc * 32 + 8 * fq; const bool prompt = u.pm < 64;
 #pragma unroll
@@ -369,10 +410,9 @@
             for (int m = 0; m < 4; ++m) {
                 const int r = rbase + ai * HALF + m * 16;
                 const float* xr = (prompt ? xp + (size_t)r * D : xs + (size_t)(r - MP) * D) + col0;
-                float* ho = hout + (size_t)r * D + col0; bf16_t* hb = HN + (size_t)r * D + col0; float ss = 0.f;
+                bf16_t* hb = HN + (size_t)r * D + col0; float ss = 0.f;
 #pragma unroll
                 for (int bj = 0; bj < 2; ++bj) { const f32x4 a = acc[ai][bj][m][0] + *(const f32x4*)(xr + bj * HALF), b = acc[ai][bj][m][1] + *(const f32x4*)(xr + bj * HALF + 4);
-                    *(f32x4*)(ho + bj * HALF) = a; *(f32x4*)(ho + bj * HALF + 4) = b;
                     ss += (a[0] * a[0] + a[1] * a[1]) + (a[2] * a[2] + a[3] * a[3]) + (b[0] * b[0] + b[1] * b[1]) + (b[2] * b[2] + b[3] * b[3]);
                     u32x4 w; w.x = cvt_pk_bf16(a[0], a[1]); w.y = cvt_pk_bf16(a[2], a[3]); w.z = cvt_pk_bf16(b[0], b[1]); w.w = cvt_pk_bf16(b[2], b[3]); *(u32x4*)(hb + bj * HALF) = w; }
                 ss += __shfl_xor(ss, 16); ss += __shfl_xor(ss, 32);
@@ -382,27 +422,25 @@
 };
 struct EpiUp {
     static constexpr bool PERM = true, AFTER_DRAIN = false;
-    bf16_t* Z; const float* rss;
+    bf16_t* Z;
     __device__ __forceinline__ void operator()(const f32x4 (&acc)[2][2][4][2], const Unit& u, int wr, int wc, int fr, int fq) const {
         const int rbase = u.pm * BM + wr * 64 + fr, col0 = u.pn * BM + wc * 32 + 8 * fq;
 #pragma unroll
         for (int ai = 0; ai < 2; ++ai)
 #pragma unroll
             for (int m = 0; m < 4; ++m) {
-                const int r = rbase + ai * HALF + m * 16;
-                const float sc = 1.0f / sqrtf(rss[r] * (1.0f / D) + EPS);
-                bf16_t* dst = Z + (size_t)r * DFF + col0;
+                bf16_t* dst = Z + (size_t)(rbase + ai * HALF + m * 16) * DFF + col0;
 #pragma unroll
                 for (int bj = 0; bj < 2; ++bj) { f32x4 a = acc[ai][bj][m][0], b = acc[ai][bj][m][1];
 #pragma unroll
-                    for (int i = 0; i < 4; ++i) { const float x = fmaxf(a[i], 0.f) * sc, y = fmaxf(b[i], 0.f) * sc; a[i] = x * x; b[i] = y * y; }
+                    for (int i = 0; i < 4; ++i) { const float x = fmaxf(a[i], 0.f), y = fmaxf(b[i], 0.f); a[i] = x * x; b[i] = y * y; }
                     u32x4 w; w.x = cvt_pk_bf16(a[0], a[1]); w.y = cvt_pk_bf16(a[2], a[3]); w.z = cvt_pk_bf16(b[0], b[1]); w.w = cvt_pk_bf16(b[2], b[3]); *(u32x4*)(dst + bj * HALF) = w; }
             }
     }
 };
 struct EpiDown {
     static constexpr bool PERM = true, AFTER_DRAIN = false;
-    float* h; float* rss;
+    bf16_t* h; const float* rss;
     __device__ __forceinline__ void operator()(const f32x4 (&acc)[2][2][4][2], const Unit& u, int wr, int wc, int fr, int fq) const {
         const int rbase = u.pm * BM + wr * 64 + fr, col0 = u.pn * BM + wc * 32 + 8 * fq;
 #pragma unroll
@@ -410,21 +448,44 @@
 #pragma unroll
             for (int m = 0; m < 4; ++m) {
                 const int r = rbase + ai * HALF + m * 16;
-                float* ho = h + (size_t)r * D + col0; float ss = 0.f;
-#pragma unroll
-                for (int bj = 0; bj < 2; ++bj) { const f32x4 a = acc[ai][bj][m][0] + *(const f32x4*)(ho + bj * HALF), b = acc[ai][bj][m][1] + *(const f32x4*)(ho + bj * HALF + 4);
-                    *(f32x4*)(ho + bj * HALF) = a; *(f32x4*)(ho + bj * HALF + 4) = b;
-                    ss += (a[0] * a[0] + a[1] * a[1]) + (a[2] * a[2] + a[3] * a[3]) + (b[0] * b[0] + b[1] * b[1]) + (b[2] * b[2] + b[3] * b[3]); }
-                ss += __shfl_xor(ss, 16); ss += __shfl_xor(ss, 32);
-                if (fq == 0) atomicAdd(rss + r, ss);
+                bf16_t* ho = h + (size_t)r * D + col0; const float sc = 1.0f / (rss[r] * (1.0f / D) + EPS);
+#pragma unroll
+                for (int bj = 0; bj < 2; ++bj) { const u32x4 hv = *(const u32x4*)(ho + bj * HALF);
+                    f32x4 a = acc[ai][bj][m][0] * sc, b = acc[ai][bj][m][1] * sc;
+                    a[0] += __builtin_bit_cast(float, hv.x << 16); a[1] += __builtin_bit_cast(float, hv.x & 0xffff0000u); a[2] += __builtin_bit_cast(float, hv.y << 16); a[3] += __builtin_bit_cast(float, hv.y & 0xffff0000u);
+                    b[0] += __builtin_bit_cast(float, hv.z << 16); b[1] += __builtin_bit_cast(float, hv.z & 0xffff0000u); b[2] += __builtin_bit_cast(float, hv.w << 16); b[3] += __builtin_bit_cast(float, hv.w & 0xffff0000u);
+                    u32x4 w; w.x = cvt_pk_bf16(a[0], a[1]); w.y = cvt_pk_bf16(a[2], a[3]); w.z = cvt_pk_bf16(b[0], b[1]); w.w = cvt_pk_bf16(b[2], b[3]); *(u32x4*)(ho + bj * HALF) = w; }
             }
     }
 };
+struct EpiPart {
+    static constexpr bool PERM = true, AFTER_DRAIN = false;
+    float* S; const float* rss;
+    __device__ __forceinline__ void operator()(const f32x4 (&acc)[2][2][4][2], const Unit& u, int wr, int wc, int fr, int fq) const {
+        const int rbase = u.pm * BM + wr * 64 + fr, col0 = u.pn * BM + wc * 32 + 8 * fq;
+#pragma unroll
+        for (int ai = 0; ai < 2; ++ai)
+#pragma unroll
+            for (int m = 0; m < 4; ++m) {
+                const int r = rbase + ai * HALF + m * 16;
+                float* so = S + (size_t)r * D + col0; const float sc = 1.0f / (rss[r] * (1.0f / D) + EPS);
+#pragma unroll
+                for (int bj = 0; bj < 2; ++bj) { *(f32x4*)(so + bj * HALF) = acc[ai][bj][m][0] * sc; *(f32x4*)(so + bj * HALF + 4) = acc[ai][bj][m][1] * sc; }
+            }
+    }
+};
+struct OneUnit {
+    Unit u; bool valid;
+    __device__ __forceinline__ bool next(int i, Unit& o) const { if (i > 0 || !valid) return false; o = u; return true; }
+    __device__ __forceinline__ void a_ready(const Unit&) const {}
+    __device__ __forceinline__ void done(const Unit&) const {}
+};
 }
 
 __device__ __forceinline__ void tr_item(const float* W, int ldw, bf16* WT, size_t ldt, LAS float* scr, int k0, int n0, int lane, const float* kscale) {
-#pragma unroll 8
-    for (int i = 0; i < 32; ++i) { const int kk = 2 * i + (lane >> 5); float v = W[(size_t)(k0 + kk) * ldw + n0 + (lane & 31)]; if (kscale) v *= kscale[k0 + kk]; scr[kk * 33 + (lane & 31)] = v; }
+#pragma unroll
+    for (int i = 0; i < 8; ++i) { const int kk = 8 * i + (lane >> 3), c4 = 4 * (lane & 7); f32x4 v = *(const GAS f32x4*)(W + (size_t)(k0 + kk) * ldw + n0 + c4); if (kscale) v = v * kscale[k0 + kk];
+        LAS float* d = scr + kk * 33 + c4; d[0] = v[0]; d[1] = v[1]; d[2] = v[2]; d[3] = v[3]; }
     LDS_WAIT(); asm volatile("" ::: "memory");
     const int c = lane & 7;
 #pragma unroll
@@ -454,76 +515,124 @@
 }
 
 namespace att {
+#ifndef ATT_QKD
+#define ATT_QKD 2
+#endif
+#ifndef ATT_PVD
+#define ATT_PVD 4
+#endif
 #ifndef ATT_SCHED_BETA
 #define ATT_SCHED_BETA
 #endif
 constexpr int KT_BYTES = 32768, STAGE = 65536;
 struct Unit { const bf16* Kb; const bf16* Vt; int ldv, ntiles, qrow0, kvh; };
 __device__ __forceinline__ void attn_unit(LAS unsigned char* lds, const Unit& U, const bf16* QB, bf16* CAT, const float* subg, float lam) {
-    const int tid = threadIdx.x, lane = tid & 63, wid = __builtin_amdgcn_readfirstlane(tid >> 6);
+    int tid = threadIdx.x; asm volatile("" : "+v"(tid));
+    const int lane = tid & 63, wid = __builtin_amdgcn_readfirstlane(tid >> 6);
     const int g = wid >> 2, c = (wid >> 1) & 1, qs = wid & 1, ql = lane & 31, h = lane >> 5;
     const int qrow = U.qrow0 + qs * 32 + ql;
-    bf16x8 qf[8];
+    bf16x8 qf[6];
+    LAS bf16x8* qx = (LAS bf16x8*)(lds + QX_OFF) + tid;
     { const bf16* qp = QB + (size_t)qrow * 2048 + (U.kvh * 2 + g) * 256 + c * 128 + 8 * h;
 #pragma unroll
-      for (int ks = 0; ks < 8; ++ks) qf[ks] = *(const GAS bf16x8*)(qp + 16 * ks); }
+      for (int ks = 0; ks < 6; ++ks) qf[ks] = *(const GAS bf16x8*)(qp + 16 * ks);
+      qx[0] = *(const GAS bf16x8*)(qp + 96); qx[512] = *(const GAS bf16x8*)(qp + 112); }
     const int kr = tid >> 5, kcc = (tid & 31) ^ (kr & 15);
-    const bf16* ksrc = U.Kb + (size_t)kr * 1024 + kcc * 8;
+    const unsigned koff = (unsigned)(kr * 1024 + kcc * 8) * 2u;
     const int ve = tid >> 3, vcc = (tid & 7) ^ ((ve >> 1) & 7);
-    const bf16* vsrc = U.Vt + (size_t)ve * U.ldv + vcc * 8;
-    const size_t vstep = (size_t)64 * U.ldv;
-#define ATT_ISSUE(t, st) do { const bf16* kp_ = ksrc + (size_t)(t) * 65536; const bf16* vp_ = vsrc + (size_t)(t) * 64; \
-        _Pragma("unroll") for (int j_ = 0; j_ < 4; ++j_) __builtin_amdgcn_global_load_lds((const unsigned*)(kp_ + (size_t)j_ * 16384), (LAS unsigned*)(lds + (st) * STAGE + wid * 1024 + j_ * 8192), 16, 0, 0); \
-        _Pragma("unroll") for (int j_ = 0; j_ < 4; ++j_) __builtin_amdgcn_global_load_lds((const unsigned*)(vp_ + j_ * vstep), (LAS unsigned*)(lds + (st) * STAGE + KT_BYTES + wid * 1024 + j_ * 8192), 16, 0, 0); } while (0)
+    const unsigned voff = (unsigned)(ve * U.ldv + vcc * 8) * 2u;
+    const char* kb0 = (const char*)U.Kb; const char* vb0 = (const char*)U.Vt;
+    const size_t vstep = (size_t)128 * U.ldv;
+#ifndef ATT_DMA_REP
+#define ATT_DMA_REP 1
+#endif
+#define ATT_ISSUE_K(t, st) do { const char* kp_ = kb0 + (size_t)(t) * 131072; \
+        _Pragma("unroll") for (int j2_ = 0; j2_ < 4 * ATT_DMA_REP; ++j2_) { const int j_ = j2_ & 3; __builtin_amdgcn_global_load_lds((const unsigned*)(kp_ + (size_t)j_ * 32768 + koff), (LAS unsigned*)(lds + (st) * STAGE + wid * 1024 + j_ * 8192), 16, 0, 0); } } while (0)
+#define ATT_ISSUE_V(t, st) do { const char* vp_ = vb0 + (size_t)(t) * 128; \
+        _Pragma("unroll") for (int j2_ = 0; j2_ < 4 * ATT_DMA_REP; ++j2_) { const int j_ = j2_ & 3; __builtin_amdgcn_global_load_lds((const unsigned*)(vp_ + j_ * vstep + voff), (LAS unsigned*)(lds + (st) * STAGE + KT_BYTES + wid * 1024 + j_ * 8192), 16, 0, 0); } } while (0)
     const int kap = (ql & 0x13) | ((ql & 4) << 1) | ((ql & 8) >> 1);
-    const int kbase = kap * 512 + c * 256, ky = 16 * ((kap & 15) ^ h);
-    const int vbase = ql * 128, vy = 16 * (((ql >> 1) & 7) ^ h);
+    const unsigned kaddr0 = (unsigned)(kap * 512 + c * 256 + 16 * ((kap & 15) ^ h));
+    const unsigned vaddr0 = (unsigned)(KT_BYTES + ql * 128 + 16 * (((ql >> 1) & 7) ^ h));
     f32x16 O[8];
 #pragma unroll
     for (int e = 0; e < 8; ++e)
 #pragma unroll
         for (int i = 0; i < 16; ++i) O[e][i] = 0.f;
-    float mrun = -__builtin_inff(), lrun = 0.f;
-    ATT_ISSUE(0, 0);
+    float mrun = 0.f, lrun = 0.f;
+    ATT_ISSUE_K(0, 0); ATT_ISSUE_V(0, 0);
     VM_WAIT(); RAW_BAR();
+    if (g == 1) RAW_BAR();
     const int nt = U.ntiles;
     for (int t = 0; t < nt; ++t) {
-        const int st = t & 1;
-        if (t + 1 < nt) ATT_ISSUE(t + 1, st ^ 1);
-        const LAS unsigned char* kt = lds + st * STAGE + kbase;
-        const LAS unsigned char* vt = lds + st * STAGE + KT_BYTES + vbase;
+        const int st = t & 1, tn = (t + 1 < nt) ? t + 1 : t;
+        const unsigned ka = kaddr0 + (unsigned)st * STAGE, va = vaddr0 + (unsigned)st * STAGE;
+        const unsigned ka5 = ka >> 5, kal = ka & 31u, va5 = va >> 5, val = va & 31u;
+#define ATT_KF(beta, ks) (*(const LAS bf16x8*)(lds + ((((ka5 ^ (unsigned)(ks)) << 5) | kal) + 16384u * (beta))))
+#define ATT_VF(e, s) (*(const LAS bf16x8*)(lds + ((((va5 ^ (unsigned)(s)) << 5) | val) + 4096u * (e))))
 #pragma unroll
         for (int beta = 0; beta < 2; ++beta) {
+            if (g == 1) __builtin_amdgcn_s_setprio(1);
             f32x16 S;
 #pragma unroll
-            for (int i = 0; i < 16; ++i) S[i] = 0.f;
-#pragma unroll
-            for (int ks = 0; ks < 8; ++ks) { const bf16x8 kf = *(const LAS bf16x8*)(kt + beta * 16384 + ((32 * ks) ^ ky)); S = __builtin_amdgcn_mfma_f32_32x32x16_bf16(kf, qf[ks], S, 0, 0, 0); }
-            float mx = S[0];
-#pragma unroll
-            for (int i = 1; i < 16; ++i) mx = fmaxf(mx, S[i]);
-            mx = fmaxf(mx, __shfl_xor(mx, 32));
-            if (__any(mx > mrun + 8.0f)) {
-                const float mn = fmaxf(mrun, mx), al = __builtin_amdgcn_exp2f(mrun - mn); mrun = mn; lrun *= al;
-#pragma unroll
-                for (int e = 0; e < 8; ++e) O[e] = O[e] * al;
+            for (int i = 0; i < 16; ++i) S[i] = -mrun;
+            { bf16x8 kf[8];
+#pragma unroll
+              for (int ks = 0; ks < 8; ++ks) kf[ks] = ATT_KF(beta, ks);
+#pragma unroll
+              for (int ks = 0; ks < 8; ++ks) S = __builtin_amdgcn_mfma_f32_32x32x16_bf16(kf[ks], (ks < 6) ? qf[ks < 6 ? ks : 0] : qx[(ks - 6) * 512], S, 0, 0, 0);
+              __builtin_amdgcn_sched_group_barrier(0x100, ATT_QKD + 2, 0);
+#pragma unroll
+              for (int ks = 0; ks < 8 - ATT_QKD; ++ks) { __builtin_amdgcn_sched_group_barrier(0x8, 1, 0); __builtin_amdgcn_sched_group_barrier(0x100, 1, 0); }
+              __builtin_amdgcn_sched_group_barrier(0x8, ATT_QKD, 0); }
+            float mx = fmaxf(fmaxf(S[0], S[1]), S[2]);
+#pragma unroll
+            for (int i = 3; i < 15; i += 2) mx = fmaxf(fmaxf(mx, S[i]), S[i + 1]);
+            mx = fmaxf(mx, S[15]);
+            mx = xhalf_max(mx);
+            const bool first = (t == 0) && (beta == 0);
+            if (first || __any(mx > 8.0f)) {
+                const float d = first ? mx : fmaxf(mx, 0.f);
+                if (!first) { const float al = __builtin_amdgcn_exp2f(-d); lrun *= al;
+#pragma unroll
+                    for (int e = 0; e < 8; ++e) O[e] = O[e] * al; }
+                mrun += d;
+#pragma unroll
+                for (int i = 0; i < 16; ++i) S[i] -= d;
             }
-            float ps = 0.f; unsigned pw[8];
-#pragma unroll
-            for (int i = 0; i < 16; i += 2) { const float p0 = __builtin_amdgcn_exp2f(S[i] - mrun), p1 = __builtin_amdgcn_exp2f(S[i + 1] - mrun); ps += p0 + p1; pw[i >> 1] = pk2(p0, p1); }
+            float ps = 0.f; bf16x8 pb[2];
+#pragma unroll
+            for (int j = 0; j < 2; ++j) { v4u w;
+#pragma unroll
+                for (int k = 0; k < 4; ++k) { const float p0 = __builtin_amdgcn_exp2f(S[8 * j + 2 * k]), p1 = __builtin_amdgcn_exp2f(S[8 * j + 2 * k + 1]); ps += p0 + p1; w[k] = cvt2bf(p0, p1); }
+                pb[j] = __builtin_bit_cast(bf16x8, w); }
             lrun += ps;
-            bf16x8 pb[2];
-#pragma unroll
-            for (int j = 0; j < 2; ++j) { v4u w; w.x = pw[4 * j]; w.y = pw[4 * j + 1]; w.z = pw[4 * j + 2]; w.w = pw[4 * j + 3]; pb[j] = __builtin_bit_cast(bf16x8, w); }
-#pragma unroll
-            for (int e = 0; e < 8; ++e)
-#pragma unroll
-                for (int j = 0; j < 2; ++j) { const bf16x8 vf = *(const LAS bf16x8*)(vt + e * 4096 + ((32 * (2 * beta + j)) ^ vy)); O[e] = __builtin_amdgcn_mfma_f32_32x32x16_bf16(vf, pb[j], O[e], 0, 0, 0); }
-            ATT_SCHED_BETA;
+            if (beta == 0) ATT_ISSUE_K(tn, st ^ 1);
+            if (g == 1) __builtin_amdgcn_s_setprio(0);
+            if (beta == 1) { if (ATT_DMA_REP == 1) asm volatile("s_waitcnt vmcnt(4)" ::: "memory"); else asm volatile("s_waitcnt vmcnt(8)" ::: "memory"); }
+            LDS_WAIT(); RAW_BAR();
+            { bf16x8 vf[8][2];
+#pragma unroll
+              for (int e = 0; e < 8; ++e)
+#pragma unroll
+                  for (int j = 0; j < 2; ++j) vf[e][j] = ATT_VF(e, 2 * beta + j);
+#pragma unroll
+              for (int e = 0; e < 8; ++e)
+#pragma unroll
+                  for (int j = 0; j < 2; ++j) O[e] = __builtin_amdgcn_mfma_f32_32x32x16_bf16(vf[e][j], pb[j], O[e], 0, 0, 0);
+              __builtin_amdgcn_sched_group_barrier(0x100, ATT_PVD, 0);
+#pragma unroll
+              for (int e = 0; e < 16 - ATT_PVD; ++e) { __builtin_amdgcn_sched_group_barrier(0x8, 1, 0); __builtin_amdgcn_sched_group_barrier(0x100, 1, 0); }
+              __builtin_amdgcn_sched_group_barrier(0x8, ATT_PVD, 0); }
+            if (beta == 0) ATT_ISSUE_V(tn, st ^ 1);
+            if (beta == 1) VM_WAIT();
+            LDS_WAIT(); RAW_BAR();
         }
-        VM_WAIT(); RAW_BAR();
-    }
-#undef ATT_ISSUE
+    }
+    if (g == 0) RAW_BAR();
+#undef ATT_KF
+#undef ATT_VF
+#undef ATT_ISSUE_K
+#undef ATT_ISSUE_V
     lrun += __shfl_xor(lrun, 32);
     const float inv = 1.0f / lrun;
     LAS float* X = (LAS float*)(lds + (g * 2 + qs) * 32768);
@@ -542,12 +651,12 @@
             for (int i = 0; i < 16; ++i) { const float o = O[e][i] * inv - lam * X[(e * 16 + i) * 64 + lane]; O[e][i] = o; ss += o * o; }
             asm volatile("" : "+v"(ss) :: "memory"); }
         ss += __shfl_xor(ss, 32);
-        const float rs = (1.0f - LAM_INIT) / sqrtf(ss * (1.0f / 256.0f) + EPS);
+        const float rs = 1.0f / sqrtf(ss * (1.0f / 256.0f) + EPS);
         bf16* orow = CAT + (size_t)qrow * D + (U.kvh * 2 + g) * 256 + 4 * h;
 #pragma unroll
         for (int e = 0; e < 8; ++e) {
 #pragma unroll
-            for (int i4 = 0; i4 < 4; ++i4) { const int e0 = 32 * e + 8 * i4; const f32x4 gv = *(const f32x4*)(subg + e0 + 4 * h);
+            for (int i4 = 0; i4 < 4; ++i4) { const int e0 = 32 * e + 8 * i4; const f32x4 gv = *(const LAS f32x4*)(lds + SUBG_OFF + (e0 + 4 * h) * 4);
                 v2u w; w.x = pk2(O[e][4 * i4] * rs * gv[0], O[e][4 * i4 + 1] * rs * gv[1]); w.y = pk2(O[e][4 * i4 + 2] * rs * gv[2], O[e][4 * i4 + 3] * rs * gv[3]);
                 *(GAS v2u*)(orow + e0) = w; }
             asm volatile("" ::: "memory"); }
@@ -557,76 +666,70 @@
 }
 
 namespace lru {
-constexpr int XP_OFF = 0, XC_OFF = 34816, XCB_OFF = 67584, CR_OFF = 84992, SEG_OFF = 88064, HC_OFF = 92160, XCB_PITCH = 272;
-__device__ __forceinline__ float sigm(float x) { return 1.0f / (1.0f + expf(-x)); }
-__device__ __forceinline__ void lru_unit(LAS unsigned char* lds, int row0, int T, int n, const float* cprev, const float* h0, float* conv_out, float* h_out,
-                                         const bf16* XR, const bf16* GG, bf16* CAT, const bf16* GWT, const float* conv_w, const float* conv_b, const float* ga_b, const float* gx_b, const float* lam) {
+constexpr int XCB_PITCH = 272;
+__device__ __forceinline__ float sigm(float x) { return __builtin_amdgcn_rcpf(1.0f + __expf(-x)); }
+__device__ __forceinline__ float em1_small(float x) { float p = 1.0f / 5040.0f; p = p * x + 1.0f / 720.0f; p = p * x + 1.0f / 120.0f; p = p * x + 1.0f / 24.0f; p = p * x + 1.0f / 6.0f; p = p * x + 0.5f; p = p * x + 1.0f; return p * x; }
+struct Job { int row0, n, nchunks; const float* cprev; const float* h0; float* conv_out; float* h_out; };
+__device__ __forceinline__ void lru_chain(LAS unsigned char* lds, const Job& J, const bf16* XR, const bf16* GG, bf16* CAT, const bf16* GWT, const float* conv_w, const float* conv_b,
+                                          const float* ga_b, const float* gx_b, const float* lam) {
     const int tid = threadIdx.x, lane = tid & 63, wid = __builtin_amdgcn_readfirstlane(tid >> 6);
-    const int ch = tid & 127, rg = __builtin_amdgcn_readfirstlane(tid >> 7), gch = n * 128 + ch;
-    LAS float* XP = (LAS float*)(lds + XP_OFF); LAS float* XC = (LAS float*)(lds + XC_OFF); LAS unsigned char* XCB = lds + XCB_OFF;
-    LAS float* CR = (LAS float*)(lds + CR_OFF); LAS float* SEG = (LAS float*)(lds + SEG_OFF); LAS float* HC = (LAS float*)(lds + HC_OFF);
+    const int nl = lane & 15, g4 = lane >> 4, ch = 16 * wid + nl, gch = J.n * 128 + ch;
+    LAS unsigned char* XCB = lds;
     const float w0 = conv_w[gch], w1 = conv_w[2048 + gch], w2 = conv_w[4096 + gch], w3 = conv_w[6144 + gch], cb = conv_b[gch];
-    const int cha = 16 * wid + (lane & 15), g4 = lane >> 4;
-    const float ba = ga_b[n * 128 + cha], bx = gx_b[n * 128 + cha], sp = log1pf(expf(-lam[n * 128 + cha]));
+    const float ba = ga_b[gch], bxv = gx_b[gch], sp = log1pf(__expf(-lam[gch]));
     bf16x8 bfr[2][4];
 #pragma unroll
     for (int gt = 0; gt < 2; ++gt)
 #pragma unroll
-        for (int ks = 0; ks < 4; ++ks) bfr[gt][ks] = *(const GAS bf16x8*)(GWT + ((size_t)(n * 256 + gt * 128 + cha)) * 128 + 32 * ks + 8 * g4);
-    if (rg == 0) HC[ch] = h0 ? h0[gch] : 0.f;
-    if (tid < 384) CR[tid] = cprev ? cprev[(tid >> 7) * 2048 + gch] : 0.f;
-    LDS_WAIT(); RAW_BAR();
-    float hlast = 0.f;
-    const int nch = T / 64;
-    for (int cs = 0; cs < nch; ++cs) {
-        const int t0 = row0 + cs * 64;
-        if (tid < 384) XP[tid] = CR[(cs & 1) * 384 + tid];
-#pragma unroll
-        for (int jj = 0; jj < 2; ++jj) { const int q = tid + 512 * jj, r = q >> 4, k = q & 15;
-            const v4u raw = *(const GAS v4u*)(XR + (size_t)(t0 + r) * 2048 + n * 128 + 8 * k);
-            f32x4 a, b; a[0] = __builtin_bit_cast(float, raw.x << 16); a[1] = __builtin_bit_cast(float, raw.x & 0xffff0000u); a[2] = __builtin_bit_cast(float, raw.y << 16); a[3] = __builtin_bit_cast(float, raw.y & 0xffff0000u);
-            b[0] = __builtin_bit_cast(float, raw.z << 16); b[1] = __builtin_bit_cast(float, raw.z & 0xffff0000u); b[2] = __builtin_bit_cast(float, raw.w << 16); b[3] = __builtin_bit_cast(float, raw.w & 0xffff0000u);
-            *(LAS f32x4*)(XP + (3 + r) * 128 + 8 * k) = a; *(LAS f32x4*)(XP + (3 + r) * 128 + 8 * k + 4) = b;
-            if (r >= 61) { LAS float* cr = CR + ((cs + 1) & 1) * 384 + (r - 61) * 128 + 8 * k; *(LAS f32x4*)cr = a; *(LAS f32x4*)(cr + 4) = b; } }
-        LDS_WAIT(); RAW_BAR();
-        { float a0 = XP[(16 * rg) * 128 + ch], a1 = XP[(16 * rg + 1) * 128 + ch], a2 = XP[(16 * rg + 2) * 128 + ch];
-#pragma unroll
-          for (int i = 0; i < 16; ++i) { const int r = 16 * rg + i; const float a3 = XP[(r + 3) * 128 + ch];
-              float xc = cb + a0 * w0; xc += a1 * w1; xc += a2 * w2; xc += a3 * w3;
-              XC[r * 128 + ch] = xc; *(LAS unsigned short*)(XCB + r * XCB_PITCH + 2 * ch) = (unsigned short)f2bf(xc); a0 = a1; a1 = a2; a2 = a3; } }
+        for (int ks = 0; ks < 4; ++ks) bfr[gt][ks] = *(const GAS bf16x8*)(GWT + ((size_t)(J.n * 256 + gt * 128 + ch)) * 128 + 32 * ks + 8 * g4);
+    float hin = J.h0 ? J.h0[gch] : 0.f;
+    float x[19], ggv[16];
+    { const bf16* xp = XR + (size_t)(J.row0 + 16 * g4 - 3) * 2048 + gch;
+#pragma unroll
+      for (int j = 0; j < 19; ++j) { if (j < 3) x[j] = (g4 == 0) ? (J.cprev ? J.cprev[j * 2048 + gch] : 0.f) : bf2f(xp[(size_t)j * 2048]); else x[j] = bf2f(xp[(size_t)j * 2048]); }
+      const bf16* gp = GG + (size_t)(J.row0 + 16 * g4) * 2048 + gch;
+#pragma unroll
+      for (int i = 0; i < 16; ++i) ggv[i] = bf2f(gp[(size_t)i * 2048]); }
+    for (int cs = 0; cs < J.nchunks; ++cs) {
+        const int t0 = J.row0 + 64 * cs;
+        float xc[16], gcur[16];
+#pragma unroll
+        for (int i = 0; i < 16; ++i) { float v = cb + x[i] * w0; v += x[i + 1] * w1; v += x[i + 2] * w2; v += x[i + 3] * w3; xc[i] = v; gcur[i] = ggv[i];
+            *(LAS unsigned short*)(XCB + (16 * g4 + i) * XCB_PITCH + 2 * ch) = (unsigned short)f2bf(v); }
+        if (cs == J.nchunks - 1 && g4 == 3) { J.conv_out[gch] = x[16]; J.conv_out[2048 + gch] = x[17]; J.conv_out[4096 + gch] = x[18]; }
+        if (cs + 1 < J.nchunks) { const bf16* xp = XR + (size_t)(t0 + 64 + 16 * g4 - 3) * 2048 + gch;
+#pragma unroll
+            for (int j = 0; j < 19; ++j) x[j] = bf2f(xp[(size_t)j * 2048]);
+            const bf16* gp = GG + (size_t)(t0 + 64 + 16 * g4) * 2048 + gch;
+#pragma unroll
+            for (int i = 0; i < 16; ++i) ggv[i] = bf2f(gp[(size_t)i * 2048]); }
         LDS_WAIT(); RAW_BAR();
         pg8::f32x4 acc[4][2];
-#pragma unroll
-        for (int rb = 0; rb < 4; ++rb) { acc[rb][0] = (pg8::f32x4){0.f, 0.f, 0.f, 0.f}; acc[rb][1] = (pg8::f32x4){0.f, 0.f, 0.f, 0.f};
-#pragma unroll
-            for (int ks = 0; ks < 4; ++ks) { const bf16x8 af = *(const LAS bf16x8*)(XCB + (16 * rb + (lane & 15)) * XCB_PITCH + (32 * ks + 8 * g4) * 2);
-                acc[rb][0] = __builtin_amdgcn_mfma_f32_16x16x32_bf16(af, bfr[0][ks], acc[rb][0], 0, 0, 0); acc[rb][1] = __builtin_amdgcn_mfma_f32_16x16x32_bf16(af, bfr[1][ks], acc[rb][1], 0, 0, 0); } }
+        { const int trow = 16 * (nl >> 2) + (nl & 3);
+#pragma unroll
+          for (int rb = 0; rb < 4; ++rb) { acc[rb][0] = (pg8::f32x4){0.f, 0.f, 0.f, 0.f}; acc[rb][1] = (pg8::f32x4){0.f, 0.f, 0.f, 0.f};
+#pragma unroll
+              for (int ks = 0; ks < 4; ++ks) { const bf16x8 af = *(const LAS bf16x8*)(XCB + (trow + 4 * rb) * XCB_PITCH + (32 * ks + 8 * g4) * 2);
+                  acc[rb][0] = __builtin_amdgcn_mfma_f32_16x16x32_bf16(af, bfr[0][ks], acc[rb][0], 0, 0, 0); acc[rb][1] = __builtin_amdgcn_mfma_f32_16x16x32_bf16(af, bfr[1][ks], acc[rb][1], 0, 0, 0); } } }
+        LDS_WAIT(); RAW_BAR();
+        float Hl[16], Pc[16]; float H = 0.f, P = 1.f;
 #pragma unroll
         for (int rb = 0; rb < 4; ++rb)
 #pragma unroll
-            for (int i = 0; i < 4; ++i) { const int t = 16 * rb + 4 * g4 + i;
-                const float r = sigm(acc[rb][0][i] + ba), ig = sigm(acc[rb][1][i] + bx), la = -8.0f * r * sp, a = expf(la), mult = sqrtf(-expm1f(2.0f * la));
-                const float xc = XC[t * 128 + cha]; XP[t * 128 + cha] = a; XC[t * 128 + cha] = mult * (ig * xc); }
-        LDS_WAIT(); RAW_BAR();
-        { float H = 0.f, P = 1.f;
-#pragma unroll
-          for (int i = 0; i < 16; ++i) { const int r = 16 * rg + i; const float a = XP[r * 128 + ch], u = XC[r * 128 + ch]; H = a * H + u; P *= a; XC[r * 128 + ch] = H; XP[r * 128 + ch] = P; }
-          SEG[(rg * 128 + ch) * 2] = P; SEG[(rg * 128 + ch) * 2 + 1] = H; }
-        LDS_WAIT(); RAW_BAR();
-        { float hin = HC[ch];
-          for (int s = 0; s < rg; ++s) hin = SEG[(s * 128 + ch) * 2] * hin + SEG[(s * 128 + ch) * 2 + 1];
-          const bf16* gp = GG + (size_t)(t0 + 16 * rg) * 2048 + n * 128 + ch; bf16* op = CAT + (size_t)(t0 + 16 * rg) * D + 2048 + n * 128 + ch;
-          float hh = 0.f;
-#pragma unroll
-          for (int i = 0; i < 16; ++i) { const int r = 16 * rg + i; hh = XC[r * 128 + ch] + XP[r * 128 + ch] * hin; const float gv = bf2f(gp[(size_t)i * 2048]); op[(size_t)i * D] = (bf16)f2bf(hh * gv); }
-          hlast = hh; }
-        LDS_WAIT(); RAW_BAR();
-        if (rg == 3) HC[ch] = hlast;
-    }
-    LDS_WAIT(); RAW_BAR();
-    if (rg == 3) h_out[gch] = hlast;
-    if (tid < 384) conv_out[(tid >> 7) * 2048 + gch] = CR[(nch & 1) * 384 + tid];
-    LDS_WAIT(); RAW_BAR();
+            for (int i = 0; i < 4; ++i) { const int j = 4 * rb + i;
+                const float r = sigm(acc[rb][0][i] + ba), ig = sigm(acc[rb][1][i] + bxv), la = -8.0f * r * sp, la2 = la + la;
+                const float a = (la > -0.25f) ? 1.0f + em1_small(la) : __expf(la), m2 = (la2 > -0.25f) ? -em1_small(la2) : 1.0f - __expf(la2), u = __builtin_amdgcn_sqrtf(m2) * (ig * xc[j]);
+                H = a * H + u; P *= a; Hl[j] = H; Pc[j] = P; }
+        float Pt = 1.f, Ht = 0.f, Pp = 1.f, Hp = 0.f;
+#pragma unroll
+        for (int s = 0; s < 4; ++s) { const float ps = __shfl(P, nl + 16 * s), hs = __shfl(H, nl + 16 * s); if (s == g4) { Pp = Pt; Hp = Ht; } Ht = ps * Ht + hs; Pt *= ps; }
+        { const float hs = Pp * hin + Hp;
+          bf16* op = CAT + (size_t)(t0 + 16 * g4) * D + 2048 + gch;
+#pragma unroll
+          for (int j = 0; j < 16; ++j) op[(size_t)j * D] = (bf16)f2bf((Hl[j] + Pc[j] * hs) * gcur[j]); }
+        hin = Pt * hin + Ht;
+    }
+    if (g4 == 0) J.h_out[gch] = hin;
 }
 }
 
@@ -650,9 +753,9 @@
     bf16* HN = (bf16*)(ws + WS_HN); bf16* Z = (bf16*)(ws + WS_Z); bf16* XN = (bf16*)(ws + WS_XN); bf16* CAT = XN; bf16* QB = (bf16*)(ws + WS_QB);
     bf16* KP = (bf16*)(ws + WS_KP); bf16* KS = (bf16*)(ws + WS_KS); bf16* VTP = (bf16*)(ws + WS_VTP); bf16* VTS = (bf16*)(ws + WS_VTS);
     bf16* XR = (bf16*)(ws + WS_XR); bf16* GG = (bf16*)(ws + WS_GG); bf16* GWT = (bf16*)(ws + WS_GWT); float* TAB = (float*)(ws + WS_TAB);
-    float* RSS1 = (float*)(ws + WS_CTL) + CW_RSS1; float* RSS2 = (float*)(ws + WS_CTL) + CW_RSS2;
-
-    for (int u = tid; u < (LDS_BYTES - LDSCTL_OFF) / 4; u += NWAVES * 64) ((LAS unsigned*)(lds + LDSCTL_OFF))[u] = 0u;
+    float* RSS1 = (float*)(ws + WS_CTL) + CW_RSS1;
+
+    for (int u = tid; u < LDSCTL_BYTES / 4; u += NWAVES * 64) ((LAS unsigned*)(lds + LDSCTL_OFF))[u] = 0u;
     __syncthreads();
     XcdBarrier bar; bar.bar = (unsigned*)(ctl + CW_BAR); bar.x = 0; bar.st = nullptr;
     if (N_LAUNCHES == 1) bar = xcd_barrier_post((unsigned*)(ctl + CW_BAR), MISC + 8);
@@ -664,17 +767,26 @@
 #define IN(k) (((PH_MASK >> (k)) & 1) && lo <= (k) && (k) < hi)
 #define BOTH(k) (IN(k) && IN((k) + 1))
 
+#ifndef P0_REPS
+#define P0_REPS 1
+#endif
+#ifndef P2_REPS
+#define P2_REPS 1
+#endif
+#ifndef P4_REPS
+#define P4_REPS 1
+#endif
     if (IN(0)) {
+      for (int rep0 = 0; rep0 < P0_REPS; ++rep0) {
         LAS float* scr = (LAS float*)(lds + wave * 16384);
         const int gw = vcu * NWAVES + wave, NGW = G * NWAVES;
-        constexpr int I_IN = 64 * 256, I_OUT = 64 * 128, I_UP = 64 * 512, I_DN = 256 * 128, I_CV = 128 * 256, I_GW = 32 * 8;
-        constexpr int NITEMS = I_IN + I_OUT + I_UP + I_DN + I_CV + I_GW;
+        constexpr int I_IN = 64 * 256, I_OUT = 64 * 128, I_UP = 64 * 512, I_CV = 128 * 256, I_GW = 32 * 8;
+        constexpr int NITEMS = I_IN + I_OUT + I_UP + I_CV + I_GW;
         for (int it = gw; it < NITEMS; it += NGW) {
             int r = it;
             if (r < I_IN) { tr_matrix_item(w_in, D, NIN, NIN, WIN, D, scr, r, lane, nullptr); continue; } r -= I_IN;
             if (r < I_OUT) { tr_matrix_item(w_out, D, D, D, WOUT, D, scr, r, lane, nullptr); continue; } r -= I_OUT;
             if (r < I_UP) { tr_matrix_item(w_up, D, DFF, DFF, WUP, D, scr, r, lane, norm_mlp); continue; } r -= I_UP;
-            if (r < I_DN) { tr_matrix_item(w_down, DFF, D, D, WDN, DFF, scr, r, lane, nullptr); continue; } r -= I_DN;
             if (r < I_CV) { const int sl = r >> 8, sb = sl >> 2, kvh = sl & 3;
                 tr_matrix_item(cache_v + (size_t)sb * PAST * 1024 + kvh * 256, PAST, 256, 1024, VTS + (size_t)sl * 256 * TKS, TKS, scr, r & 255, lane, nullptr); continue; } r -= I_CV;
             { const int gi = r >> 3, gt = gi >> 4, nb = gi & 15;
@@ -697,75 +809,142 @@
             for (int j = 0; j < 2; ++j) { const f32x4 a = src[j * 128 + lane * 2], b = src[j * 128 + lane * 2 + 1]; v4u w; w.x = pk2(a[0], a[1]); w.y = pk2(a[2], a[3]); w.z = pk2(b[0], b[1]); w.w = pk2(b[2], b[3]); dst[j * 64 + lane] = w; }
         }
         for (int jb = gw; jb < 1024; jb += NGW) rope_entry(jb * 64 + lane, TAB);
+      }
         if (BOTH(0)) GRID_BAR();
     }
 
     if (IN(1)) {
-        pg8::Gemm g{XN, WIN, M, NIN, D}; pg8::StaticOrder S; S.init(M, NIN, G, bx);
+        pg8::Gemm g{XN, WIN, M, NIN, D, D}; pg8::StaticOrder S; S.init(M, NIN, G, bx);
         pg8::EpiProj E{QB, KP, KS, VTP, VTS, XR, GG, out, TAB};
+#ifndef P1_REPS
+#define P1_REPS 1
+#endif
+        for (int rep1 = 0; rep1 < P1_REPS; ++rep1)
         pg8::gemm_phase<pg8::EpiProj, pg8::StaticOrder, PG8_ALIGN, PG8_SP2>(lds, g, S, E);
         if (BOTH(1)) GRID_BAR();
     }
 
     if (IN(2)) {
+      for (int rep2 = 0; rep2 < P2_REPS; ++rep2) {
 #ifndef P2_NO_LRU
-        for (int u = bx; u < 64 + 512; u += G) {
-            if (u < 64) { const int b = u >> 4, n = u & 15;
-                lru::lru_unit(lds, b * TP, TP, n, nullptr, nullptr, out + O_CP + (size_t)b * 3 * LW, out + O_LP + (size_t)b * LW, XR, GG, CAT, GWT, conv_w, conv_b, gate_a_b, gate_x_b, lru_lambda);
-            } else { const int v = u - 64, sb = v >> 4, n = v & 15;
-                lru::lru_unit(lds, MP + sb * TS, TS, n, state_conv + (size_t)sb * 3 * LW, state_lru + (size_t)sb * LW, out + O_CS + (size_t)sb * 3 * LW, out + O_LS + (size_t)sb * LW, XR, GG, CAT, GWT, conv_w, conv_b, gate_a_b, gate_x_b, lru_lambda);
-            }
+        if (args.variant != 1) {
+            lru::Job J;
+            if (bx < 64) { const int b = bx >> 4;
+                J.row0 = b * TP; J.n = bx & 15; J.nchunks = TP / 64; J.cprev = nullptr; J.h0 = nullptr; J.conv_out = out + O_CP + (size_t)b * 3 * LW; J.h_out = out + O_LP + (size_t)b * LW;
+                lru::lru_chain(lds, J, XR, GG, CAT, GWT, conv_w, conv_b, gate_a_b, gate_x_b, lru_lambda);
+            } else for (int v = bx - 64; v < 512; v += G - 64) { const int sb = v >> 4;
+                J.row0 = MP + sb * TS; J.n = v & 15; J.nchunks = 1; J.cprev = state_conv + (size_t)sb * 3 * LW; J.h0 = state_lru + (size_t)sb * LW;
+                J.conv_out = out + O_CS + (size_t)sb * 3 * LW; J.h_out = out + O_LS + (size_t)sb * LW;
+                lru::lru_chain(lds, J, XR, GG, CAT, GWT, conv_w, conv_b, gate_a_b, gate_x_b, lru_lambda); }
         }
 #endif
 #ifndef P2_NO_ATT
         float lam;
         { const float d1 = wave_sum(lq1[lane] * lk1[lane] + lq1[lane + 64] * lk1[lane + 64]), d2 = wave_sum(lq2[lane] * lk2[lane] + lq2[lane + 64] * lk2[lane + 64]); lam = expf(d1) - expf(d2) + LAM_INIT; }
+        if (tid < 256) ((LAS float*)(lds + SUBG_OFF))[tid] = subln_g[tid] * (1.0f - LAM_INIT);
+        const unsigned myq = xb_xcc_id() & 7u; unsigned qdone = 0u;
+        if (args.variant != 2)
         for (;;) {
-            if (tid == 0) MISC[16] = __hip_atomic_fetch_add((unsigned*)(ctl + CW_QCTR), 1u, RLX_AGENT);
+            if (tid == 0) { unsigned res = 0xffffffffu;
+                for (unsigned k = 0; k < 8u; ++k) { const unsigned q = (myq + k) & 7u; if ((qdone >> q) & 1u) continue;
+                    const unsigned p = __hip_atomic_fetch_add((unsigned*)(ctl + CW_QCTR + 64 * (q + 8 * (rep2 + args.qslot))), 1u, RLX_AGENT);
+                    if (p < 144u) { res = q * 256u + p; break; } qdone |= 1u << q; }
+                MISC[16] = res; }
             LDS_WAIT(); RAW_BAR();
-            const int idx = (int)MISC[16];
+            const unsigned res = (unsigned)__builtin_amdgcn_readfirstlane((int)MISC[16]);
             LDS_WAIT(); RAW_BAR();
-            if (idx >= 1152) break;
+            if (res == 0xffffffffu) break;
+            const int q = (int)(res >> 8), p = (int)(res & 255u);
             att::Unit U;
-            int pu = -1, su = -1;
-            if (idx < 496) pu = idx; else if (idx < 624) su = idx - 496; else pu = idx - 128;
+            int qc = -1, pair = 0, su = -1;
+            if (p < 62) { qc = 63 - (p >> 1); pair = 2 * q + (p & 1); } else if (p < 78) su = 16 * q + (p - 62); else { const int r = p - 78; qc = 32 - (r >> 1); pair = 2 * q + (r & 1); }
             if (su >= 0) { const int sb = su >> 2, kvh = su & 3; U.Kb = KS + (size_t)sb * TKS * 1024 + kvh * 256; U.Vt = VTS + (size_t)(sb * 4 + kvh) * 256 * TKS; U.ldv = TKS; U.ntiles = TKS / 64; U.qrow0 = MP + sb * TS; U.kvh = kvh; }
-            else { const int qc = 63 - (pu >> 4), bk = pu & 15, b = bk >> 2, kvh = bk & 3; U.Kb = KP + (size_t)b * TP * 1024 + kvh * 256; U.Vt = VTP + (size_t)(b * 4 + kvh) * 256 * TP; U.ldv = TP; U.ntiles = qc + 1; U.qrow0 = b * TP + qc * 64; U.kvh = kvh; }
+            else { const int b = pair >> 2, kvh = pair & 3; U.Kb = KP + (size_t)b * TP * 1024 + kvh * 256; U.Vt = VTP + (size_t)(b * 4 + kvh) * 256 * TP; U.ldv = TP; U.ntiles = qc + 1; U.qrow0 = b * TP + qc * 64; U.kvh = kvh; }
             att::attn_unit(lds, U, QB, CAT, subln_g, lam);
         }
 #endif
+      }
         if (BOTH(2)) GRID_BAR();
     }
 
     if (IN(3)) {
-        pg8::Gemm g{CAT, WOUT, M, D, D}; pg8::StaticOrder S; S.init(M, D, G, bx);
-        pg8::EpiRes1 E{x_prompt, x_sample, out + O_Y, HN, RSS1};
+        pg8::Gemm g{CAT, WOUT, M, D, D, D}; pg8::StaticOrder S; S.init(M, D, G, bx);
+        pg8::EpiRes1 E{x_prompt, x_sample, HN, RSS1};
         pg8::gemm_phase<pg8::EpiRes1, pg8::StaticOrder, PG8_ALIGN, PG8_SP2>(lds, g, S, E);
+        {
+            const int nfull = (72 * 16) % G, nidle = G - nfull;
+            if (nfull > 0 && bx >= nfull) { LAS float* scr = (LAS float*)(lds + wave * 16384);
+                for (int it = (bx - nfull) * NWAVES + wave; it < 256 * 128; it += nidle * NWAVES) tr_matrix_item(w_down, DFF, D, D, WDN, DFF, scr, it, lane, nullptr); }
+            else if (nfull == 0) { LAS float* scr = (LAS float*)(lds + wave * 16384);
+                for (int it = bx * NWAVES + wave; it < 256 * 128; it += G * NWAVES) tr_matrix_item(w_down, DFF, D, D, WDN, DFF, scr, it, lane, nullptr); } }
         if (BOTH(3)) GRID_BAR();
     }
 
     if (IN(4)) {
-        pg8::Gemm g{HN, WUP, M, DFF, D}; pg8::StaticOrder S; S.init(M, DFF, G, bx);
-        pg8::EpiUp E{Z, RSS1};
+        pg8::Gemm g{HN, WUP, M, DFF, D, D}; pg8::StaticOrder S; S.init(M, DFF, G, bx);
+        pg8::EpiUp E{Z};
+        for (int rep4 = 0; rep4 < P4_REPS; ++rep4)
         pg8::gemm_phase<pg8::EpiUp, pg8::StaticOrder, PG8_ALIGN, PG8_SP2>(lds, g, S, E);
         if (BOTH(4)) GRID_BAR();
     }
 
     if (IN(5)) {
-        pg8::Gemm g{Z, WDN, M, D, DFF}; pg8::StaticOrder S; S.init(M, D, G, bx);
-        pg8::EpiDown E{out + O_Y, RSS2};
-        pg8::gemm_phase<pg8::EpiDown, pg8::StaticOrder, PG8_ALIGN, PG8_SP2>(lds, g, S, E);
-        if (BOTH(5)) GRID_BAR();
+#define P5_SIGNAL(p) do { asm volatile("s_waitcnt vmcnt(0)" ::: "memory"); __syncthreads(); \
+        if (tid == 0) { __builtin_amdgcn_fence(__ATOMIC_RELEASE, "agent"); asm volatile("s_waitcnt vmcnt(0)" ::: "memory"); (void)xb_add((unsigned*)(ctl + CW_P6) + (p), 1u); } } while (0)
+        { const int hu = vcu, tile = hu >> 1, kh = hu & 1;
+          pg8::Gemm g{Z + (size_t)MP * DFF + (size_t)kh * (DFF / 2), WDN + (size_t)kh * (DFF / 2), MS, D, DFF / 2, DFF};
+          pg8::OneUnit S; S.u.pm = tile & 7; S.u.pn = tile >> 3; S.valid = (G == 256);
+          pg8::EpiPart E{(float*)(ws + WS_SP) + (size_t)kh * MS * D, RSS1 + MP};
+          pg8::gemm_phase<pg8::EpiPart, pg8::OneUnit, false, PG8_SP2>(lds, g, S, E); }
+        P5_SIGNAL(64 * 8);
+        { pg8::Gemm g{Z, WDN, MP, D, DFF, DFF}; pg8::StaticOrder S; S.init(MP, D, G, bx);
+          pg8::EpiDown E{HN, RSS1};
+          pg8::gemm_phase<pg8::EpiDown, pg8::StaticOrder, PG8_ALIGN, PG8_SP2>(lds, g, S, E); }
+        P5_SIGNAL(64 * (bx & 7));
+#undef P5_SIGNAL
+        if (BOTH(5) && G != 256) GRID_BAR();
     }
 
     if (IN(6)) {
-        const int gw = vcu * NWAVES + wave, NGW = G * NWAVES;
-        for (int m = gw; m < M; m += NGW) {
-            GAS f32x4* yr = (GAS f32x4*)(out + O_Y + (size_t)m * D) + lane;
-            const float rstd = 1.0f / sqrtf(RSS2[m] * (1.0f / D) + EPS);
-#pragma unroll
-            for (int j = 0; j < 16; ++j) { const f32x4 gv = ((const GAS f32x4*)norm_final)[lane + 64 * j]; yr[64 * j] = yr[64 * j] * rstd * gv; }
+        const float* SP = (const float*)(ws + WS_SP);
+#define P6_ROW(m_) do { const int m = (m_); \
+            GAS f32x4* yr = (GAS f32x4*)(out + O_Y + (size_t)m * D) + lane; \
+            const GAS v2u* hr = (const GAS v2u*)(HN + (size_t)m * D) + lane; \
+            f32x4 v[16]; float s = 0.f; \
+            _Pragma("unroll") for (int j = 0; j < 16; ++j) { const v2u hv = hr[64 * j]; v[j][0] = __builtin_bit_cast(float, hv.x << 16); v[j][1] = __builtin_bit_cast(float, hv.x & 0xffff0000u); v[j][2] = __builtin_bit_cast(float, hv.y << 16); v[j][3] = __builtin_bit_cast(float, hv.y & 0xffff0000u); } \
+            if (m >= MP) { const GAS f32x4* p0 = (const GAS f32x4*)(SP + (size_t)(m - MP) * D) + lane; const GAS f32x4* p1 = (const GAS f32x4*)(SP + (size_t)(MS + m - MP) * D) + lane; \
+                _Pragma("unroll") for (int j = 0; j < 16; ++j) v[j] = v[j] + p0[64 * j] + p1[64 * j]; } \
+            _Pragma("unroll") for (int j = 0; j < 16; ++j) s += (v[j][0] * v[j][0] + v[j][1] * v[j][1]) + (v[j][2] * v[j][2] + v[j][3] * v[j][3]); \
+            const float rstd = 1.0f / sqrtf(wave_sum(s) * (1.0f / D) + EPS); \
+            _Pragma("unroll") for (int j = 0; j < 16; ++j) { const f32x4 gv = ((const GAS f32x4*)norm_final)[lane + 64 * j]; yr[64 * j] = v[j] * rstd * gv; } } while (0)
+        if (G == 256) {
+            unsigned* pc = (unsigned*)(ctl + CW_P6); unsigned* bw = (unsigned*)(ctl + CW_BAR);
+            const unsigned myg = (unsigned)bx & 7u; unsigned pend = 0x1ffu;
+            for (;;) {
+                if (tid == 0) { unsigned res = 0xffffffffu, sp = 0u;
+                    while (pend) {
+                        for (unsigned k = 0; k < 9u; ++k) { const unsigned sx = (k == 0u) ? myg : (k == 1u) ? 8u : ((myg + k - 1u) & 7u);
+                            if (!((pend >> sx) & 1u)) continue;
+                            if (xb_ld(pc + 64 * sx) < (sx == 8u ? 256u : 32u)) continue;
+                            const unsigned p = xb_add(pc + 1024 + 64 * sx, 1u);
+                            if (p < 64u) { res = sx * 256u + p; break; } pend &= ~(1u << sx); }
+                        if (res != 0xffffffffu || !pend) break;
+                        __builtin_amdgcn_s_sleep(2);
+                        if ((++sp & 255u) == 0u) { if (xb_ld(&bw[XB_TMO])) break; if (sp > XB_SPIN_CAP) { atomicAdd(&bw[XB_TMO], 1u); break; } } }
+                    __builtin_amdgcn_fence(__ATOMIC_ACQUIRE, "agent"); asm volatile("s_waitcnt vmcnt(0)" ::: "memory");
+                    MISC[16] = res; }
+                LDS_WAIT(); RAW_BAR();
+                const unsigned res = (unsigned)__builtin_amdgcn_readfirstlane((int)MISC[16]);
+                LDS_WAIT(); RAW_BAR();
+                if (res == 0xffffffffu) break;
+                const int sx = (int)(res >> 8), r0 = (sx == 8 ? MP : sx * 2048) + 32 * (int)(res & 255u) + wave;
+                P6_ROW(r0); P6_ROW(r0 + 8); P6_ROW(r0 + 16); P6_ROW(r0 + 24);
+            }
+        } else {
+            const int gw = vcu * NWAVES + wave, NGW = G * NWAVES;
+            for (int m2 = gw; m2 < M; m2 += NGW) P6_ROW(m2);
         }
+#undef P6_ROW
     }
 #undef IN
 #undef BOTH
@@ -782,14 +961,21 @@
         if (hipOccupancyMaxActiveBlocksPerMultiprocessor(&per_cu, (const void*)mega_fwd, NWAVES * 64, LDS_BYTES) != hipSuccess || per_cu < 1) { fprintf(stderr, "kernel_launch: occupancy query reports %d workgroups per CU\n", per_cu); }
         (void)hipGetLastError();
         grid = cus;
+        if (grid != 256) { fprintf(stderr, "kernel_launch: built for a 256-CU device (got %d); nothing launched\n", cus); grid = -1; return; }
     }
     if (grid < 0) return;
     if (hipMemsetAsync((char*)d_ws + WS_CTL, 0, CTL_ZERO_BYTES, stream) != hipSuccess) return;
     Args a{};
     for (int i = 0; i < 25; ++i) a.in[i] = (const float*)d_in[i];
     a.out = (float*)d_out; a.ws = (unsigned char*)d_ws;
+#ifdef PROBE_SEQ
+    const int seq[] = PROBE_SEQ; int nq = 0;
+    for (int li = 0; li < (int)(sizeof(seq) / sizeof(seq[0])); ++li) {
+        a.ph_lo = seq[li] % 10; a.ph_hi = seq[li] % 10 + 1; a.variant = seq[li] / 10; a.qslot = (seq[li] % 10 == 2) ? nq++ : 0;
+#else
     for (int li = 0; li < N_LAUNCHES; ++li) {
         a.ph_lo = (N_LAUNCHES == 1) ? 0 : li; a.ph_hi = (N_LAUNCHES == 1) ? N_PHASES : li + 1;
+#endif
         hipLaunchKernelGGL(mega_fwd, dim3(grid), dim3(NWAVES * 64), LDS_BYTES, stream, a);
         const hipError_t le = hipPeekAtLastError();
         if (le != hipSuccess) { fprintf(stderr, "kernel_launch: launch %d failed: %s\n", li, hipGetErrorName(le)); break; }
```
